# Kernel optimization log

Hardware: AMD Instinct MI355X
Metric: run time of the kernel (lower is better)

The kernel has to match this reference:

```python
"""One inference step of a hybrid streaming encoder trunk (DEPTH layers) for two request groups sharing the same weights.

Each layer: RMSNorm -> ONE combined input projection whose columns are partitioned among three parallel head groups
(A: Griffin RG-LRU with width-4 causal conv and GeLU gate branch, B: gated linear attention (GLA, chunked, low-rank gate),
C: Mamba-2 SSD with grouped B/C, causal conv on x/B/C, SiLU gate) -> concat -> ONE output projection -> residual;
RMSNorm -> gated MLP with causal width-3 depthwise conv on the gate branch -> residual;
per-layer input embedding p[i] projected to D_MODEL, times a sigmoid gate from the (normalised) residual -> residual.
Final RMSNorm. All mixers are per-frame causal (hence chunk-causal). No positional encoding.

Inputs: x_prompt (BATCH,SEQ,D_MODEL), x_sample (DEC_BATCH,DEC_SEQ,D_MODEL),
  state_lru_conv (DEPTH,DEC_BATCH,3,D_LRU), state_lru_h (DEPTH,DEC_BATCH,D_LRU),
  state_gla (DEPTH,DEC_BATCH,GLA_HEADS,GLA_DK,GLA_DV), state_ssd_conv (DEPTH,DEC_BATCH,3,SSD_XBC),
  state_ssd (DEPTH,DEC_BATCH,SSD_HEADS,SSD_HEAD_DIM,SSD_STATE), state_ffn_conv (DEPTH,DEC_BATCH,2,D_FF),
  p_prompt (DEPTH,BATCH,SEQ,256), p_sample (DEPTH,DEC_BATCH,DEC_SEQ,256), then weights (leading DEPTH axis).
Output tuple:
  y_prompt (BATCH,SEQ,D_MODEL), y_sample (DEC_BATCH,DEC_SEQ,D_MODEL),
  prompt states (leading DEPTH,BATCH): lru_conv (..,3,D_LRU), lru_h (..,D_LRU), gla (..,GLA_HEADS,GLA_DK,GLA_DV),
    ssd_conv (..,3,SSD_XBC), ssd (..,SSD_HEADS,SSD_HEAD_DIM,SSD_STATE), ffn_conv (..,2,D_FF),
  sample states (leading DEPTH,DEC_BATCH) in the same six layouts.
"""
import math
import jax
import jax.numpy as jnp
from jax import lax
import numpy as np

D_MODEL = 1024
BATCH = 2
SEQ = 8192
DEPTH = 2
DEC_BATCH = 8
DEC_SEQ = 64

CHUNK = 64
EPS = 1e-6
D_PLE = 256
D_FF = 3072
FFN_CONV = 3
D_LRU = 512
LRU_HEADS = 8
LRU_HEAD_DIM = D_LRU // LRU_HEADS
LRU_CONV = 4
LRU_C = 8.0
GLA_HEADS = 4
GLA_DK = 64
GLA_DV = 128
GLA_KEY = GLA_HEADS * GLA_DK
GLA_VAL = GLA_HEADS * GLA_DV
GLA_RANK = 16
GLA_TAU = 16.0
SSD_HEADS = 8
SSD_HEAD_DIM = 64
SSD_INNER = SSD_HEADS * SSD_HEAD_DIM
SSD_GROUPS = 2
SSD_STATE = 128
SSD_CONV = 4
SSD_XBC = SSD_INNER + 2 * SSD_GROUPS * SSD_STATE
D_MIX = D_LRU + GLA_VAL + SSD_INNER
IN_WIDTHS = (D_LRU, D_LRU, GLA_KEY, GLA_KEY, GLA_VAL, GLA_VAL, GLA_RANK, SSD_INNER, SSD_XBC, SSD_HEADS)
D_IN = D_LRU * 2 + GLA_KEY * 2 + GLA_VAL * 2 + GLA_RANK + SSD_INNER + SSD_XBC + SSD_HEADS


def rmsnorm(x, g):
    xf = x.astype(jnp.float32)
    y = xf * lax.rsqrt(jnp.mean(xf * xf, axis=-1, keepdims=True) + EPS)
    return (y * g.astype(jnp.float32)).astype(x.dtype)


def causal_dwconv(x, buf, w, b):
    T = x.shape[1]
    width = w.shape[0]
    xp = jnp.concatenate([buf.astype(x.dtype), x], axis=1)
    y = b
    for j in range(width):
        y = y + xp[:, j:j + T] * w[j]
    return y, xp[:, T:].astype(buf.dtype)


def _linear_combine(left, right):
    a1, b1 = left
    a2, b2 = right
    return a1 * a2, a2 * b1 + b2


def rglru_mixer(xb, gb, conv_buf, h0, conv_w, conv_b, w_r, b_r, w_i, b_i, lam):
    """Griffin recurrent block: conv -> RG-LRU, times GeLU gate branch."""
    B, T, _ = xb.shape
    f32 = jnp.float32
    xc, new_buf = causal_dwconv(xb, conv_buf, conv_w, conv_b)
    xh = xc.reshape(B, T, LRU_HEADS, LRU_HEAD_DIM)
    r = jax.nn.sigmoid((jnp.einsum('bthi,hij->bthj', xh, w_r).reshape(B, T, D_LRU) + b_r).astype(f32))
    i_g = jax.nn.sigmoid((jnp.einsum('bthi,hij->bthj', xh, w_i).reshape(B, T, D_LRU) + b_i).astype(f32))
    log_a = -LRU_C * jax.nn.softplus(-lam.astype(f32)) * r
    a = jnp.exp(log_a)
    u = jnp.sqrt(-jnp.expm1(2.0 * log_a)) * (i_g * xc.astype(f32))
    u = u.at[:, 0].add(a[:, 0] * h0.astype(f32))
    _, h = lax.associative_scan(_linear_combine, (a, u), axis=1)
    y = h * jax.nn.gelu(gb.astype(f32), approximate=True)
    return y.astype(xb.dtype), new_buf, h[:, -1].astype(h0.dtype)


def gla_mixer(q, k, v, g, lr, S0, w_lr, b_lr, norm_g):
    """Gated linear attention: S_t = diag(alpha_t) S_{t-1} + k_t^T v_t ; o_t = q_t S_t (chunked, per-token causal)."""
    B, T, _ = q.shape
    L = min(CHUNK, T)
    N = T // L
    f32 = jnp.float32
    log_alpha = jax.nn.log_sigmoid((lr @ w_lr + b_lr).astype(f32)) / GLA_TAU
    shp_k = (B, N, L, GLA_HEADS, GLA_DK)
    qc = q.astype(f32).reshape(shp_k) * (GLA_DK ** -0.5)
    kc = k.astype(f32).reshape(shp_k)
    vc = v.astype(f32).reshape(B, N, L, GLA_HEADS, GLA_DV)
    cum = jnp.cumsum(log_alpha.reshape(shp_k), axis=2)
    last = cum[:, :, -1]
    q_dec = qc * jnp.exp(cum)
    k_inv = kc * jnp.exp(-cum)
    k_end = kc * jnp.exp(last[:, :, None] - cum)
    mask = jnp.tril(jnp.ones((L, L), dtype=bool))
    scores = jnp.where(mask, jnp.einsum('bnihd,bnjhd->bnhij', q_dec, k_inv), 0.0)
    o_intra = jnp.einsum('bnhij,bnjhe->bnihe', scores, vc)
    dS = jnp.einsum('bnjhd,bnjhe->bnhde', k_end, vc)

    def step(S, inp):
        dec, ds = inp
        return dec[..., None] * S + ds, S

    S_last, S_prev = lax.scan(step, S0.astype(f32), (jnp.moveaxis(jnp.exp(last), 1, 0), jnp.moveaxis(dS, 1, 0)))
    S_prev = jnp.moveaxis(S_prev, 0, 1)
    o = o_intra + jnp.einsum('bnihd,bnhde->bnihe', q_dec, S_prev)
    o = o * lax.rsqrt(jnp.mean(o * o, axis=-1, keepdims=True) + EPS)
    o = o.reshape(B, T, GLA_VAL) * norm_g.astype(f32)
    o = o * jax.nn.silu(g.astype(f32))
    return o.astype(q.dtype), S_last.astype(S0.dtype)


def ssd_mixer(z, xbc, dt_raw, conv_buf, S0, conv_w, conv_b, dt_bias, a_log, d_skip, norm_g):
    """Mamba-2 SSD: h_t = exp(dt_t A) h_{t-1} + dt_t x_t B_t^T ; y_t = h_t C_t + D x_t (chunked, per-token causal)."""
    B, T, _ = z.shape
    L = min(CHUNK, T)
    N = T // L
    f32 = jnp.float32
    xbc_c, new_buf = causal_dwconv(xbc, conv_buf, conv_w, conv_b)
    xbc_c = jax.nn.silu(xbc_c.astype(f32))
    xs, Bm, Cm = jnp.split(xbc_c, [SSD_INNER, SSD_INNER + SSD_GROUPS * SSD_STATE], axis=-1)
    rep = SSD_HEADS // SSD_GROUPS
    xh = xs.reshape(B, N, L, SSD_HEADS, SSD_HEAD_DIM)
    Bh = jnp.repeat(Bm.reshape(B, T, SSD_GROUPS, SSD_STATE), rep, axis=2).reshape(B, N, L, SSD_HEADS, SSD_STATE)
    Ch = jnp.repeat(Cm.reshape(B, T, SSD_GROUPS, SSD_STATE), rep, axis=2).reshape(B, N, L, SSD_HEADS, SSD_STATE)
    dt = jax.nn.softplus(dt_raw.astype(f32) + dt_bias.astype(f32)).reshape(B, N, L, SSD_HEADS)
    dA = dt * -jnp.exp(a_log.astype(f32))
    cum = jnp.cumsum(dA, axis=2)
    last = cum[:, :, -1]
    cum_h = jnp.moveaxis(cum, 2, 3)
    seg = cum_h[..., :, None] - cum_h[..., None, :]
    mask = jnp.tril(jnp.ones((L, L), dtype=bool))
    decay = jnp.where(mask, jnp.exp(jnp.where(mask, seg, 0.0)), 0.0)
    scores = jnp.einsum('bnihs,bnjhs->bnhij', Ch, Bh) * decay * jnp.moveaxis(dt, 2, 3)[..., None, :]
    y = jnp.einsum('bnhij,bnjhp->bnihp', scores, xh)
    w_end = jnp.exp(last[:, :, None] - cum) * dt
    dS = jnp.einsum('bnjh,bnjhs,bnjhp->bnhps', w_end, Bh, xh)

    def step(S, inp):
        dec, ds = inp
        return dec[..., None, None] * S + ds, S

    S_last, S_prev = lax.scan(step, S0.astype(f32), (jnp.moveaxis(jnp.exp(last), 1, 0), jnp.moveaxis(dS, 1, 0)))
    S_prev = jnp.moveaxis(S_prev, 0, 1)
    y = y + jnp.einsum('bnihs,bnhps->bnihp', Ch, S_prev) * jnp.exp(cum)[..., None]
    y = y + d_skip.astype(f32)[:, None] * xh
    y = y.reshape(B, T, SSD_INNER) * jax.nn.silu(z.astype(f32))
    y = rmsnorm(y, norm_g)
    return y.astype(z.dtype), new_buf, S_last.astype(S0.dtype)


def conv_ffn(xn, buf, w_gate, w_up, conv_w, conv_b, w_down):
    """Gated MLP with causal depthwise conv (width 3) on the gate branch before GeLU."""
    g, new_buf = causal_dwconv(xn @ w_gate, buf, conv_w, conv_b)
    return (jax.nn.gelu(g, approximate=True) * (xn @ w_up)) @ w_down, new_buf


def run_trunk(x, p, lru_conv, lru_h, gla_S, ssd_conv, ssd_S, ffn_conv, weights):
    (norm_mix, w_in, lru_conv_w, lru_conv_b, lru_w_r, lru_b_r, lru_w_i, lru_b_i, lru_lambda,
     gla_w_lr, gla_b_lr, gla_norm, ssd_conv_w, ssd_conv_b, ssd_dt_bias, ssd_a_log, ssd_d, ssd_norm,
     w_out, norm_ffn, ffn_w_gate, ffn_w_up, ffn_conv_w, ffn_conv_b, ffn_w_down,
     norm_ple, ple_w_gate, ple_w_proj, norm_final) = weights
    offsets = np.cumsum(IN_WIDTHS)[:-1].tolist()
    n_lc, n_lh, n_gs, n_sc, n_ss, n_fc = [], [], [], [], [], []
    for i in range(DEPTH):
        xn = rmsnorm(x, norm_mix[i])
        (a_x, a_g, b_q, b_k, b_v, b_g, b_lr, c_z, c_xbc, c_dt) = jnp.split(xn @ w_in[i], offsets, axis=-1)
        ya, nbuf_a, nh_a = rglru_mixer(a_x, a_g, lru_conv[i], lru_h[i], lru_conv_w[i], lru_conv_b[i],
                                       lru_w_r[i], lru_b_r[i], lru_w_i[i], lru_b_i[i], lru_lambda[i])
        yb, nS_b = gla_mixer(b_q, b_k, b_v, b_g, b_lr, gla_S[i], gla_w_lr[i], gla_b_lr[i], gla_norm[i])
        yc, nbuf_c, nS_c = ssd_mixer(c_z, c_xbc, c_dt, ssd_conv[i], ssd_S[i], ssd_conv_w[i], ssd_conv_b[i],
                                     ssd_dt_bias[i], ssd_a_log[i], ssd_d[i], ssd_norm[i])
        x = x + jnp.concatenate([ya, yb, yc], axis=-1) @ w_out[i]
        f, nbuf_f = conv_ffn(rmsnorm(x, norm_ffn[i]), ffn_conv[i], ffn_w_gate[i], ffn_w_up[i],
                             ffn_conv_w[i], ffn_conv_b[i], ffn_w_down[i])
        x = x + f
        gate = jax.nn.sigmoid(rmsnorm(x, norm_ple[i]) @ ple_w_gate[i])
        x = x + gate * (p[i] @ ple_w_proj[i])
        n_lc.append(nbuf_a)
        n_lh.append(nh_a)
        n_gs.append(nS_b)
        n_sc.append(nbuf_c)
        n_ss.append(nS_c)
        n_fc.append(nbuf_f)
    y = rmsnorm(x, norm_final)
    return (y, jnp.stack(n_lc), jnp.stack(n_lh), jnp.stack(n_gs), jnp.stack(n_sc), jnp.stack(n_ss), jnp.stack(n_fc))


def setup_inputs(seed: int = 0) -> dict:
    key = jax.random.key(seed)
    keys = jax.random.split(key, 48)
    counter = [0]

    def nk():
        counter[0] += 1
        return keys[counter[0] - 1]

    def normal(shape, scale):
        return jax.random.normal(nk(), shape, jnp.float32) * scale

    def gain(shape):
        return 1.0 + normal(shape, 0.02)

    a_pow = jax.random.uniform(nk(), (DEPTH, D_LRU), jnp.float32, 0.9, 0.999)
    sig = a_pow ** (1.0 / LRU_C)
    dt0 = jnp.exp(jax.random.uniform(nk(), (DEPTH, SSD_HEADS), jnp.float32, math.log(1e-3), math.log(1e-1)))
    return {
        "x_prompt": normal((BATCH, SEQ, D_MODEL), 1.0),
        "x_sample": normal((DEC_BATCH, DEC_SEQ, D_MODEL), 1.0),
        "state_lru_conv": normal((DEPTH, DEC_BATCH, LRU_CONV - 1, D_LRU), 1.0),
        "state_lru_h": normal((DEPTH, DEC_BATCH, D_LRU), 0.5),
        "state_gla": normal((DEPTH, DEC_BATCH, GLA_HEADS, GLA_DK, GLA_DV), 0.1),
        "state_ssd_conv": normal((DEPTH, DEC_BATCH, SSD_CONV - 1, SSD_XBC), 1.0),
        "state_ssd": normal((DEPTH, DEC_BATCH, SSD_HEADS, SSD_HEAD_DIM, SSD_STATE), 0.1),
        "state_ffn_conv": normal((DEPTH, DEC_BATCH, FFN_CONV - 1, D_FF), 1.0),
        "p_prompt": normal((DEPTH, BATCH, SEQ, D_PLE), 1.0),
        "p_sample": normal((DEPTH, DEC_BATCH, DEC_SEQ, D_PLE), 1.0),
        "norm_mix": gain((DEPTH, D_MODEL)),
        "w_in": normal((DEPTH, D_MODEL, D_IN), D_MODEL ** -0.5),
        "lru_conv_w": normal((DEPTH, LRU_CONV, D_LRU), LRU_CONV ** -0.5),
        "lru_conv_b": normal((DEPTH, D_LRU), 0.01),
        "lru_w_r": normal((DEPTH, LRU_HEADS, LRU_HEAD_DIM, LRU_HEAD_DIM), LRU_HEAD_DIM ** -0.5),
        "lru_b_r": normal((DEPTH, D_LRU), 0.01),
        "lru_w_i": normal((DEPTH, LRU_HEADS, LRU_HEAD_DIM, LRU_HEAD_DIM), LRU_HEAD_DIM ** -0.5),
        "lru_b_i": normal((DEPTH, D_LRU), 0.01),
        "lru_lambda": jnp.log(sig) - jnp.log1p(-sig),
        "gla_w_lr": normal((DEPTH, GLA_RANK, GLA_KEY), GLA_RANK ** -0.5),
        "gla_b_lr": normal((DEPTH, GLA_KEY), 0.1),
        "gla_norm": gain((DEPTH, GLA_VAL)),
        "ssd_conv_w": normal((DEPTH, SSD_CONV, SSD_XBC), SSD_CONV ** -0.5),
        "ssd_conv_b": normal((DEPTH, SSD_XBC), 0.01),
        "ssd_dt_bias": dt0 + jnp.log(-jnp.expm1(-dt0)),
        "ssd_a_log": jnp.log(jax.random.uniform(nk(), (DEPTH, SSD_HEADS), jnp.float32, 1.0, 16.0)),
        "ssd_d": gain((DEPTH, SSD_HEADS)),
        "ssd_norm": gain((DEPTH, SSD_INNER)),
        "w_out": normal((DEPTH, D_MIX, D_MODEL), D_MIX ** -0.5),
        "norm_ffn": gain((DEPTH, D_MODEL)),
        "ffn_w_gate": normal((DEPTH, D_MODEL, D_FF), D_MODEL ** -0.5),
        "ffn_w_up": normal((DEPTH, D_MODEL, D_FF), D_MODEL ** -0.5),
        "ffn_conv_w": normal((DEPTH, FFN_CONV, D_FF), FFN_CONV ** -0.5),
        "ffn_conv_b": normal((DEPTH, D_FF), 0.01),
        "ffn_w_down": normal((DEPTH, D_FF, D_MODEL), D_FF ** -0.5),
        "norm_ple": gain((DEPTH, D_MODEL)),
        "ple_w_gate": normal((DEPTH, D_MODEL, D_MODEL), D_MODEL ** -0.5),
        "ple_w_proj": normal((DEPTH, D_PLE, D_MODEL), D_PLE ** -0.5),
        "norm_final": gain((D_MODEL,)),
    }


def reference(x_prompt, x_sample, state_lru_conv, state_lru_h, state_gla, state_ssd_conv, state_ssd, state_ffn_conv,
              p_prompt, p_sample, norm_mix, w_in, lru_conv_w, lru_conv_b, lru_w_r, lru_b_r, lru_w_i, lru_b_i,
              lru_lambda, gla_w_lr, gla_b_lr, gla_norm, ssd_conv_w, ssd_conv_b, ssd_dt_bias, ssd_a_log, ssd_d,
              ssd_norm, w_out, norm_ffn, ffn_w_gate, ffn_w_up, ffn_conv_w, ffn_conv_b, ffn_w_down, norm_ple,
              ple_w_gate, ple_w_proj, norm_final):
    weights = (norm_mix, w_in, lru_conv_w, lru_conv_b, lru_w_r, lru_b_r, lru_w_i, lru_b_i, lru_lambda,
               gla_w_lr, gla_b_lr, gla_norm, ssd_conv_w, ssd_conv_b, ssd_dt_bias, ssd_a_log, ssd_d, ssd_norm,
               w_out, norm_ffn, ffn_w_gate, ffn_w_up, ffn_conv_w, ffn_conv_b, ffn_w_down,
               norm_ple, ple_w_gate, ple_w_proj, norm_final)
    bp = x_prompt.shape[0]
    dt = x_prompt.dtype
    (y_prompt, p_lru_conv, p_lru_h, p_gla, p_ssd_conv, p_ssd, p_ffn_conv) = run_trunk(
        x_prompt, p_prompt,
        jnp.zeros((DEPTH, bp, LRU_CONV - 1, D_LRU), dt),
        jnp.zeros((DEPTH, bp, D_LRU), dt),
        jnp.zeros((DEPTH, bp, GLA_HEADS, GLA_DK, GLA_DV), dt),
        jnp.zeros((DEPTH, bp, SSD_CONV - 1, SSD_XBC), dt),
        jnp.zeros((DEPTH, bp, SSD_HEADS, SSD_HEAD_DIM, SSD_STATE), dt),
        jnp.zeros((DEPTH, bp, FFN_CONV - 1, D_FF), dt),
        weights)
    (y_sample, s_lru_conv, s_lru_h, s_gla, s_ssd_conv, s_ssd, s_ffn_conv) = run_trunk(
        x_sample, p_sample, state_lru_conv, state_lru_h, state_gla, state_ssd_conv, state_ssd, state_ffn_conv,
        weights)
    return (y_prompt, y_sample, p_lru_conv, p_lru_h, p_gla, p_ssd_conv, p_ssd, p_ffn_conv,
            s_lru_conv, s_lru_h, s_gla, s_ssd_conv, s_ssd, s_ffn_conv)
```

## Files before the change

kernel.hip:

```cpp
#include <hip/hip_runtime.h>
#include <cstdio>
#include <cstdint>

#define DI __device__ __forceinline__
#define LAS __attribute__((address_space(3)))
typedef unsigned short bf16_t;
typedef short bf16x8 __attribute__((ext_vector_type(8)));
typedef short s16x4 __attribute__((ext_vector_type(4)));
typedef float f32x4 __attribute__((ext_vector_type(4)));
typedef float f32x2 __attribute__((ext_vector_type(2)));
typedef unsigned u32x4 __attribute__((ext_vector_type(4)));
typedef unsigned u32x2 __attribute__((ext_vector_type(2)));

#ifndef MK_PER_PHASE
#define MK_PER_PHASE 0
#endif

constexpr int DEPTH = 2, D = 1024, MP = 16384, MS = 512, M = MP + MS;
constexpr int DIN = 4120, DINP = 4352, DFF = 3072, DMIX = 1536, DPLE = 256;
constexpr int NCH = M / 64;
constexpr float EPS = 1e-6f;
constexpr int PC_AX = 0, PC_BQ = 512, PC_BK = 768, PC_BV = 1024, PC_BLR = 1536, PC_XBC = 1552, PC_DT = 2576, PC_PAD = 2584, PC_Y = 2816, PC_AG = 2816, PC_BG = 3328, PC_CZ = 3840;

enum { I_XP = 0, I_XS, I_SLC, I_SLH, I_SG, I_SSC, I_SS, I_SFC, I_PP, I_PS, I_NMIX, I_WIN, I_LCW, I_LCB, I_LWR, I_LBR, I_LWI, I_LBI, I_LAM, I_GWLR, I_GBLR, I_GNORM,
       I_SCW, I_SCB, I_SDTB, I_SALOG, I_SD, I_SNORM, I_WOUT, I_NFFN, I_WG, I_WU, I_FCW, I_FCB, I_WD, I_NPLE, I_PWG, I_PWP, I_NFIN, N_IN };
constexpr size_t O_Y = 0;
constexpr size_t O_PLC = (size_t)M * D;
constexpr size_t O_PLH = O_PLC + 2 * 2 * 3 * 512;
constexpr size_t O_PG = O_PLH + 2 * 2 * 512;
constexpr size_t O_PSC = O_PG + 2 * 2 * 4 * 64 * 128;
constexpr size_t O_PS = O_PSC + 2 * 2 * 3 * 1024;
constexpr size_t O_PFC = O_PS + 2 * 2 * 8 * 64 * 128;
constexpr size_t O_SLC = O_PFC + 2 * 2 * 2 * 3072;
constexpr size_t O_SLH = O_SLC + 2 * 8 * 3 * 512;
constexpr size_t O_SG = O_SLH + 2 * 8 * 512;
constexpr size_t O_SSC = O_SG + 2 * 8 * 4 * 64 * 128;
constexpr size_t O_SS = O_SSC + 2 * 8 * 3 * 1024;
constexpr size_t O_SFC = O_SS + 2 * 8 * 8 * 64 * 128;
constexpr size_t O_END = O_SFC + 2 * 8 * 2 * 3072;

constexpr size_t MiB = 1u << 20;
constexpr size_t al4k(size_t x) { return (x + 4095) & ~(size_t)4095; }
constexpr int XB_PAD = 256;
constexpr int XB_ROWS = XB_PAD + M + 128;
constexpr size_t WS_CTL = 0, CTL_ZERO_BYTES = 64 * 1024;
constexpr size_t WS_WIN = al4k(WS_CTL + CTL_ZERO_BYTES);
constexpr size_t WS_WOUT = al4k(WS_WIN + (size_t)DINP * D * 2);
constexpr size_t WS_WGU = al4k(WS_WOUT + (size_t)D * DMIX * 2);
constexpr size_t WS_WD = al4k(WS_WGU + (size_t)2 * DFF * D * 2);
constexpr size_t WS_WPG = al4k(WS_WD + (size_t)D * DFF * 2);
constexpr size_t WS_WPP = al4k(WS_WPG + (size_t)D * D * 2);
constexpr size_t WS_LRUW = al4k(WS_WPP + (size_t)D * DPLE * 2);
constexpr size_t WS_RSS = al4k(WS_LRUW + (size_t)DEPTH * 2 * 8 * 4096 * 2);
constexpr size_t WS_RSSN = al4k(WS_RSS + (size_t)XB_ROWS * 64);
constexpr size_t WS_PSS = al4k(WS_RSSN + (size_t)XB_ROWS * 64);
constexpr size_t WS_LRUS = al4k(WS_PSS + (size_t)M * 64);
constexpr size_t WS_DEC = al4k(WS_LRUS + (size_t)3 * NCH * 512 * 4);
constexpr size_t WS_PB = al4k(WS_DEC + (size_t)(64 * 4 * 64 + 64 * 8) * 4);
constexpr size_t WS_XB = al4k(WS_PB + (size_t)M * DPLE * 2);
constexpr size_t WS_DS = al4k(WS_XB + (size_t)XB_ROWS * D * 2);
constexpr size_t WS_XBN = WS_DS;
constexpr size_t WS_R = al4k(WS_DS + (size_t)M * D * 2);
constexpr size_t WS_PPO = WS_R + 100 * MiB;
constexpr size_t WS_END = WS_R + (size_t)M * DINP * 2;
static_assert(WS_END <= 256 * MiB, "workspace");
static_assert((size_t)64 * 12 * 8192 * 4 <= (size_t)M * D * 2, "DS fits the XBN slot");
static_assert((size_t)M * DFF * 2 <= 100 * MiB && WS_PPO + (size_t)M * D * 2 <= WS_END, "overlay");

DI float bf2f(bf16_t b) { return __uint_as_float(((unsigned)b) << 16); }
DI unsigned f2bf(float f) { unsigned u = __float_as_uint(f); return (u + 0x7fffu + ((u >> 16) & 1u)) >> 16; }
DI unsigned pk2(float lo, float hi) { return f2bf(lo) | (f2bf(hi) << 16); }
DI float sigm(float x) { return __builtin_amdgcn_rcpf(1.f + __expf(-x)); }
DI float silu_f(float x) { return x * __builtin_amdgcn_rcpf(1.f + __expf(-x)); }
DI float gelu_t(float x) { const float u = 1.5957691216f * (x + 0.044715f * x * x * x); return x * __builtin_amdgcn_rcpf(1.f + __expf(-u)); }
DI float softplus_f(float x) { return fmaxf(x, 0.f) + log1pf(__expf(-fabsf(x))); }
DI float logsig_f(float x) { return fminf(x, 0.f) - log1pf(__expf(-fabsf(x))); }
template <int CTRL> DI float dpp_ror(float x) { return __builtin_bit_cast(float, __builtin_amdgcn_update_dpp(0, __builtin_bit_cast(int, x), CTRL, 0xf, 0xf, false)); }
DI void unpack8(const u32x4 v, float (&o)[8]) {
#pragma unroll
    for (int i = 0; i < 4; ++i) { o[2 * i] = __uint_as_float(v[i] << 16); o[2 * i + 1] = __uint_as_float(v[i] & 0xffff0000u); }
}
DI u32x4 pack8(const float (&o)[8]) { u32x4 r; r.x = pk2(o[0], o[1]); r.y = pk2(o[2], o[3]); r.z = pk2(o[4], o[5]); r.w = pk2(o[6], o[7]); return r; }
DI int lane_id() { int l; asm volatile("v_mbcnt_lo_u32_b32 %0, -1, 0\n\tv_mbcnt_hi_u32_b32 %0, -1, %0" : "=v"(l)); return l; }
#define LDS_WAIT() asm volatile("s_waitcnt lgkmcnt(0)" ::: "memory")
#define VM_WAIT() asm volatile("s_waitcnt vmcnt(0)" ::: "memory")

namespace pg8 {
constexpr int BM = 256, BK = 64, HALF = 128, HTB = HALF * BK * 2, STAGE_BYTES = 8 * HTB, NXCD = 8, WGM = 8;
__host__ __device__ __forceinline__ int lds_byte(int r, int c) { const int st = (r >> 4) * 2 + (c >> 5), rr = r & 15, cc = c & 31, ob = rr * 64 + cc * 2; return st * 1024 + (ob ^ (((ob >> 9) & 1) << 5)); }
__host__ __device__ __forceinline__ void stage_rc(int b, int& R, int& C) { const int st = b / 1024, sb = b % 1024, swz = sb ^ (((sb >> 9) & 1) << 5); R = (st >> 1) * 16 + swz / 64; C = (st & 1) * 32 + (swz % 64) / 2; }
__host__ __device__ __forceinline__ int perm32(int rho) { const int n = rho >> 4, i = rho & 15; return 8 * (i >> 2) + 4 * n + (i & 3); }

struct Unit { int pm, pn, arow; };
struct Gemm { const bf16_t* A; const bf16_t* Bt; int lda, ldb, K; };

struct StaticOrder {
    int nM, nN, nwg, G, c, shifted;
    __device__ void init(int nM_, int nN_, int G_, int c_, int shifted_) { nM = nM_; nN = nN_; nwg = nM * nN; G = G_; c = c_; shifted = shifted_; }
    __device__ bool next(int i, Unit& u) const {
        const long L = (long)i * G + c; if (L >= nwg) return false;
        int wgid = (int)L; { const int q = nwg / NXCD, r = nwg % NXCD, xcd = wgid % NXCD, off = wgid / NXCD; wgid = (xcd < r ? xcd * (q + 1) : r * (q + 1) + (xcd - r) * q) + off; }
        const int nig = WGM * nN, gid = wgid / nig, fm = gid * WGM, gsz = (nM - fm) < WGM ? (nM - fm) : WGM;
        u.pm = fm + ((wgid % nig) % gsz); u.pn = (wgid % nig) / gsz; u.arow = shifted ? 254 * u.pm - 2 : 256 * u.pm; return true;
    }
};
DI unsigned cvt_pk_bf16(float lo, float hi) { unsigned r; asm volatile("v_cvt_pk_bf16_f32 %0, %1, %2" : "=v"(r) : "v"(lo), "v"(hi)); return r; }

template <class Epi, class Sched>
DI void gemm_phase(LAS unsigned char* lds, const Gemm g, const Sched& S, const Epi& E, int wid) {
    const int lane = lane_id(), tid = wid * 64 + lane, wr = wid >> 2, wc = wid & 3, fr = lane & 15, fq = lane >> 4;
    const int K = g.K, nt = K / BK;
    unsigned voffA[2], voffB[2];
#pragma unroll
    for (int i = 0; i < 2; ++i) { int R, C; stage_rc(tid * 16 + i * 8192, R, C); const int Rb = Epi::PERM ? ((R & ~31) + perm32(R & 31)) : R;
        voffA[i] = (unsigned)(R * g.lda + C) * 2u; voffB[i] = (unsigned)(Rb * g.ldb + C) * 2u; }
    const size_t kstep = (size_t)(BK * 2);
    const size_t hstepA = (size_t)HALF * g.lda * 2, hstepB = (size_t)HALF * g.ldb * 2;
    const unsigned ldsw = (unsigned)wid * 1024u;
    const int aoff = lds_byte(wr * 64 + fr, fq * 8), boff = lds_byte(wc * 32 + fr, fq * 8);
#define PG8_SA(b, h) (((b) * 2 + (h)) * HTB)
#define PG8_SB(b, h) ((4 + (b) * 2 + (h)) * HTB)
#define PG8_STAGE(bufoff, gbase, voff) do { _Pragma("unroll") for (int _i = 0; _i < 2; ++_i) \
        __builtin_amdgcn_global_load_lds((const unsigned*)((const char*)(gbase) + (voff)[_i]), (LAS unsigned*)(lds + (bufoff) + ldsw + _i * 8192), 16, 0, 0); } while (0)
#define PG8_LDA(dst, b, h) do { _Pragma("unroll") for (int m = 0; m < 4; ++m) _Pragma("unroll") for (int k = 0; k < 2; ++k) dst[m][k] = *(const LAS bf16x8*)(lds + PG8_SA(b, h) + aoff + m * 2048 + k * 1024); } while (0)
#define PG8_LDB(dst, b, h) do { _Pragma("unroll") for (int n = 0; n < 2; ++n) _Pragma("unroll") for (int k = 0; k < 2; ++k) dst[n][k] = *(const LAS bf16x8*)(lds + PG8_SB(b, h) + boff + n * 2048 + k * 1024); } while (0)
#define PG8_MMA(ai, bj, At, Bt) do { __builtin_amdgcn_s_setprio(1); _Pragma("unroll") for (int m = 0; m < 4; ++m) _Pragma("unroll") for (int n = 0; n < 2; ++n) _Pragma("unroll") for (int k = 0; k < 2; ++k) \
        acc[ai][bj][m][n] = __builtin_amdgcn_mfma_f32_16x16x32_bf16(Bt[n][k], At[m][k], acc[ai][bj][m][n], 0, 0, 0); __builtin_amdgcn_s_setprio(0); } while (0)
#define PG8_WAIT_V(n) asm volatile("s_waitcnt vmcnt(" #n ")" ::: "memory")
#define PG8_WAIT_L(n) asm volatile("s_waitcnt lgkmcnt(" #n ")" ::: "memory")
#define PG8_BAR __builtin_amdgcn_s_barrier()
#define PG8_SCHED __builtin_amdgcn_sched_barrier(0)
    Unit cur, nxt; int ui = 0;
    if (!S.next(0, cur)) return;
    f32x4 acc[2][2][4][2];
#pragma unroll
    for (int a = 0; a < 2; ++a)
#pragma unroll
        for (int b = 0; b < 2; ++b)
#pragma unroll
            for (int m = 0; m < 4; ++m)
#pragma unroll
                for (int n = 0; n < 2; ++n) acc[a][b][m][n] = (f32x4){0.f, 0.f, 0.f, 0.f};
    bf16x8 At[4][2], B0[2][2], B1[2][2];
    const char* cA = (const char*)g.A + (long)cur.arow * g.lda * 2; const char* cB = (const char*)g.Bt + (size_t)cur.pn * 256 * g.ldb * 2;
    PG8_STAGE(PG8_SB(0, 0), cB, voffB); PG8_STAGE(PG8_SB(0, 1), cB + hstepB, voffB); PG8_STAGE(PG8_SA(0, 0), cA, voffA); PG8_STAGE(PG8_SA(0, 1), cA + hstepA, voffA);
    if (wr == 1) PG8_BAR;
    PG8_WAIT_V(2); PG8_BAR;
    PG8_STAGE(PG8_SB(1, 0), cB + kstep, voffB); PG8_STAGE(PG8_SA(1, 0), cA + kstep, voffA); PG8_STAGE(PG8_SB(1, 1), cB + hstepB + kstep, voffB);
    PG8_WAIT_V(6); PG8_BAR;
    for (;;) {
        const bool has_next = S.next(ui + 1, nxt);
        const char* nA = has_next ? (const char*)g.A + (long)nxt.arow * g.lda * 2 : cA; const char* nB = has_next ? (const char*)g.Bt + (size_t)nxt.pn * 256 * g.ldb * 2 : cB;
#pragma unroll 1
        for (int t = 0; t < nt; t += 2) {
            const bool last = (t == nt - 2);
            const char* a1 = cA + (size_t)(t + 1) * kstep;
            const char* a2 = last ? nA : cA + (size_t)(t + 2) * kstep; const char* b2 = last ? nB : cB + (size_t)(t + 2) * kstep;
            const char* a3 = a2 + kstep; const char* b3 = b2 + kstep;
            PG8_LDB(B0, 0, 0); PG8_LDB(B1, 0, 1); PG8_SCHED; PG8_LDA(At, 0, 0); PG8_STAGE(PG8_SA(1, 1), a1 + hstepA, voffA);
            PG8_WAIT_V(8); PG8_WAIT_L(0); PG8_BAR; PG8_MMA(0, 0, At, B0); PG8_MMA(0, 1, At, B1); PG8_BAR; PG8_SCHED;
            PG8_LDA(At, 0, 1); PG8_STAGE(PG8_SB(0, 0), b2, voffB); PG8_STAGE(PG8_SB(0, 1), b2 + hstepB, voffB); PG8_STAGE(PG8_SA(0, 0), a2, voffA);
            PG8_WAIT_V(8); PG8_WAIT_L(0); PG8_BAR; PG8_MMA(1, 0, At, B0); PG8_MMA(1, 1, At, B1); PG8_BAR; PG8_SCHED;
            PG8_LDB(B0, 1, 0); PG8_LDB(B1, 1, 1); PG8_SCHED; PG8_LDA(At, 1, 0); PG8_STAGE(PG8_SA(0, 1), a2 + hstepA, voffA);
            PG8_WAIT_V(8); PG8_WAIT_L(0); PG8_BAR; PG8_MMA(0, 0, At, B0); PG8_MMA(0, 1, At, B1); PG8_BAR; PG8_SCHED;
            PG8_LDA(At, 1, 1); PG8_STAGE(PG8_SB(1, 0), b3, voffB); PG8_STAGE(PG8_SB(1, 1), b3 + hstepB, voffB); PG8_STAGE(PG8_SA(1, 0), a3, voffA);
            PG8_WAIT_V(8); PG8_WAIT_L(0); PG8_BAR; PG8_MMA(1, 0, At, B0); PG8_MMA(1, 1, At, B1); PG8_BAR; PG8_SCHED;
        }
        if (wr == 0) PG8_BAR;
        { const int l2 = lane_id(); E(acc, cur, wr, wc, l2 & 15, l2 >> 4, lds); }
        if (!has_next) break;
#pragma unroll
        for (int a = 0; a < 2; ++a)
#pragma unroll
            for (int b = 0; b < 2; ++b)
#pragma unroll
                for (int m = 0; m < 4; ++m)
#pragma unroll
                    for (int n = 0; n < 2; ++n) acc[a][b][m][n] = (f32x4){0.f, 0.f, 0.f, 0.f};
        cur = nxt; cA = nA; cB = nB; ++ui;
        if (wr == 1) PG8_BAR;
    }
    PG8_WAIT_V(0);
    PG8_BAR;
#undef PG8_SA
#undef PG8_SB
#undef PG8_STAGE
#undef PG8_LDA
#undef PG8_LDB
#undef PG8_MMA
#undef PG8_WAIT_V
#undef PG8_WAIT_L
#undef PG8_BAR
#undef PG8_SCHED
}
}

#define XB_TMO      128
#define XB_XCNT(j)  (256  + 64 * (j))
#define XB_XSUB(j)  (1280 + 64 * (j))
#define XB_XGEN(j)  (2304 + 64 * (j))
#define XB_TOP      3328
#define XB_TOPGEN   3392
#define XCD_BAR_WORDS 3456
#define XB_SPIN_CAP (1u << 18)
DI unsigned xb_ld(unsigned* p)              { return __hip_atomic_load(p, __ATOMIC_RELAXED, __HIP_MEMORY_SCOPE_AGENT); }
DI unsigned xb_add(unsigned* p, unsigned v) { return __hip_atomic_fetch_add(p, v, __ATOMIC_RELAXED, __HIP_MEMORY_SCOPE_AGENT); }
DI unsigned xb_xcc_id() { return (unsigned)__builtin_amdgcn_s_getreg((3 << 11) | 20) & 0xFu; }
#define XB_SPIN(cond, bar) do { unsigned _sp = 0; while (cond) { __builtin_amdgcn_s_sleep(1); \
    if ((++_sp & 255u) == 0u) { if (xb_ld(&(bar)[XB_TMO])) break; if (_sp > XB_SPIN_CAP) { atomicAdd(&(bar)[XB_TMO], 1u); break; } } } } while (0)
struct XcdBarrier { unsigned* bar; unsigned x; volatile LAS unsigned* st; };
DI XcdBarrier xcd_barrier_post(unsigned* bar, volatile LAS unsigned* st, bool t0) {
    XcdBarrier b; b.bar = bar; b.x = xb_xcc_id(); b.st = st;
    if (t0) (void)xb_add(&bar[XB_XCNT(b.x)], 1u);
    return b;
}
DI void xcd_barrier_complete(unsigned* bar, unsigned x, unsigned& nloc, unsigned& nx) {
    const unsigned G = gridDim.x * gridDim.y * gridDim.z;
    unsigned sum, cnt, mine, sp = 0u;
    for (;;) {
        sum = 0u; cnt = 0u; mine = 0u;
#pragma unroll
        for (unsigned j = 0; j < 16; ++j) { const unsigned c = xb_ld(&bar[XB_XCNT(j)]); sum += c; cnt += (c > 0u) ? 1u : 0u; mine = (j == x) ? c : mine; }
        if (sum == G) break;
        __builtin_amdgcn_s_sleep(1);
        if ((++sp & 255u) == 0u) { if (xb_ld(&bar[XB_TMO])) break; if (sp > XB_SPIN_CAP) { atomicAdd(&bar[XB_TMO], 1u); break; } }
    }
    nloc = mine > 0u ? mine : 1u; nx = cnt > 0u ? cnt : 1u;
}
DI void xcd_barrier(const XcdBarrier& b, bool t0) {
    asm volatile("s_waitcnt vmcnt(0)" ::: "memory");
    __syncthreads();
    if (t0) {
        unsigned* bar = b.bar;
        __builtin_amdgcn_s_waitcnt(0);
        unsigned nloc = b.st[0], nx = b.st[1];
        if (nloc == 0u) { xcd_barrier_complete(bar, b.x, nloc, nx); b.st[0] = nloc; b.st[1] = nx; }
        const unsigned old = xb_add(&bar[XB_XSUB(b.x)], 1u);
        const unsigned gen = old / nloc;
        if (old + 1u == (gen + 1u) * nloc) {
            __builtin_amdgcn_fence(__ATOMIC_RELEASE, "agent");
            asm volatile("s_waitcnt vmcnt(0)" ::: "memory");
            const unsigned og = xb_add(&bar[XB_TOP], 1u);
            const unsigned tg = og / nx;
            if (og + 1u == (tg + 1u) * nx) xb_add(&bar[XB_TOPGEN], 1u);
            else XB_SPIN(xb_ld(&bar[XB_TOPGEN]) == tg, bar);
            __builtin_amdgcn_fence(__ATOMIC_ACQUIRE, "agent");
            xb_add(&bar[XB_XGEN(b.x)], 1u);
            asm volatile("s_waitcnt vmcnt(0)" ::: "memory");
        } else {
            XB_SPIN(xb_ld(&bar[XB_XGEN(b.x)]) == gen, bar);
            __builtin_amdgcn_fence(__ATOMIC_ACQUIRE, "agent");
            asm volatile("s_waitcnt vmcnt(0)" ::: "memory");
        }
    }
    __syncthreads();
}

constexpr int NWAVES = 8;
constexpr int RING_BYTES = 131072;
constexpr int XG_OFF = RING_BYTES;
constexpr int MISC_OFF = RING_BYTES + 8192;
constexpr int LDS_BYTES = 147456;

struct Args { const float* in[N_IN]; float* out; unsigned char* ws; int ph_lo, ph_hi, use_bar, pad; };

struct Ctx {
    LAS unsigned char* lds;
    const float* const* in; float* out; unsigned char* ws;
    int tid, lane, wave, G, vcu;
};
#define OPAQUE_CTX(C) do { asm volatile("" : "+v"((C).tid), "+v"((C).lane)); asm volatile("" : "+s"((C).wave), "+s"((C).vcu)); } while (0)
DI bf16_t* wsb(const Ctx& F, size_t off) { return (bf16_t*)(F.ws + off); }
DI float* wsf(const Ctx& F, size_t off) { return (float*)(F.ws + off); }

DI bool chunk_first(int c) { return c == 0 || c == 128 || c >= 256; }
DI bool chunk_last(int c) { return c == 127 || c >= 255; }
DI int chunk_seq(int c) { return c < 128 ? 0 : (c < 256 ? 1 : c - 254); }
DI float* st_out(const Ctx& F, size_t offp, size_t offs, int layer, int seq, int per) {
    return seq < 2 ? F.out + offp + (size_t)(layer * 2 + seq) * per : F.out + offs + (size_t)(layer * 8 + (seq - 2)) * per;
}

DI float wave_sum(float v) {
#pragma unroll
    for (int o = 1; o < 64; o <<= 1) v += __shfl_xor(v, o);
    return v;
}
DI int win_dst(int n) {
    if (n < 512) return PC_AX + n;
    if (n < 1024) return PC_AG + (n - 512);
    if (n < 1280) return PC_BQ + (n - 1024);
    if (n < 1536) return PC_BK + (n - 1280);
    if (n < 2048) return PC_BV + (n - 1536);
    if (n < 2560) return PC_BG + (n - 2048);
    if (n < 2576) return PC_BLR + (n - 2560);
    if (n < 3088) return PC_CZ + (n - 2576);
    if (n < 4112) return PC_XBC + (n - 3088);
    return PC_DT + (n - 4112);
}
DI int map_row(int mode, int n) {
    if (mode == 1) return win_dst(n);
    if (mode == 2) return 256 * (n >> 7) + (n & 127);
    if (mode == 3) return 256 * (n >> 7) + 128 + (n & 127);
    return n;
}
DI void tr_item(const float* W, int K, int N, bf16_t* WT, int mode, const float* g, LAS float* scr, int item, int lane) {
    const int nblk = (N + 31) / 32, kb = item / nblk, nb = item % nblk, k0 = 64 * kb, n0 = 32 * nb;
#pragma unroll 8
    for (int i = 0; i < 32; ++i) { const int kk = 2 * i + (lane >> 5), n = n0 + (lane & 31); float v = n < N ? W[(size_t)(k0 + kk) * N + n] : 0.f; if (g) v *= g[k0 + kk]; scr[kk * 33 + (lane & 31)] = v; }
    LDS_WAIT();
    const int c = lane & 7;
#pragma unroll
    for (int j = 0; j < 4; ++j) { const int n = (lane >> 3) + 8 * j; const LAS float* s = scr + (8 * c) * 33 + n;
        u32x4 o; o.x = pk2(s[0 * 33], s[1 * 33]); o.y = pk2(s[2 * 33], s[3 * 33]); o.z = pk2(s[4 * 33], s[5 * 33]); o.w = pk2(s[6 * 33], s[7 * 33]);
        if (n0 + n < N) *(u32x4*)(WT + (size_t)map_row(mode, n0 + n) * K + k0 + 8 * c) = o; }
    LDS_WAIT();
}
DI void convert_set(const Ctx& F, int layer, int which, int wgi, int nwg) {
    LAS float* scr = (LAS float*)(F.lds + F.wave * 16384);
    const int gw = wgi * NWAVES + F.wave, NGW = nwg * NWAVES;
    int base = 0;
#define CONV_MAT(cond, Wp, K_, N_, WTp, mode_, gp) if (cond) { const int ni = ((K_) / 64) * (((N_) + 31) / 32); \
        for (int it = gw - base; it < ni; it += NGW) { if (it >= 0) tr_item(Wp, K_, N_, WTp, mode_, gp, scr, it, F.lane); } base = (base + ni) % NGW; }
    CONV_MAT(which & 1, F.in[I_WIN] + (size_t)layer * D * DIN, D, DIN, wsb(F, WS_WIN), 1, F.in[I_NMIX] + layer * D)
    CONV_MAT(which & 2, F.in[I_WOUT] + (size_t)layer * DMIX * D, DMIX, D, wsb(F, WS_WOUT), 0, (const float*)nullptr)
    CONV_MAT(which & 4, F.in[I_WG] + (size_t)layer * D * DFF, D, DFF, wsb(F, WS_WGU), 2, F.in[I_NFFN] + layer * D)
    CONV_MAT(which & 4, F.in[I_WU] + (size_t)layer * D * DFF, D, DFF, wsb(F, WS_WGU), 3, F.in[I_NFFN] + layer * D)
    CONV_MAT(which & 8, F.in[I_WD] + (size_t)layer * DFF * D, DFF, D, wsb(F, WS_WD), 0, (const float*)nullptr)
    CONV_MAT(which & 16, F.in[I_PWG] + (size_t)layer * D * D, D, D, wsb(F, WS_WPG), 0, F.in[I_NPLE] + layer * D)
    CONV_MAT(which & 32, F.in[I_PWP] + (size_t)layer * DPLE * D, DPLE, D, wsb(F, WS_WPP), 0, (const float*)nullptr)
    if (which & 128) {
        for (int it = gw; it < DEPTH * 2 * 8 * 2; it += NGW) { const int mat = it >> 1, sub = it & 1, l = mat >> 4, ri = (mat >> 3) & 1, h = mat & 7;
            tr_item(F.in[ri ? I_LWI : I_LWR] + (size_t)(l * 8 + h) * 4096, 64, 64, wsb(F, WS_LRUW) + (size_t)((l * 2 + ri) * 8 + h) * 4096, 0, nullptr, scr, sub, F.lane); }
    }
#undef CONV_MAT
    if (which & 1) {
        u32x4* z = (u32x4*)(wsb(F, WS_WIN) + (size_t)PC_PAD * D); const int n16 = (PC_Y - PC_PAD) * D * 2 / 16;
        u32x4 zv = (u32x4){0u, 0u, 0u, 0u}; asm volatile("" : "+v"(zv));
        for (int i = wgi * 512 + F.tid; i < n16; i += nwg * 512) z[i] = zv;
    }
    if (which & 64) {
        const float* pp = F.in[I_PP] + (size_t)layer * MP * DPLE; const float* ps = F.in[I_PS] + (size_t)layer * MS * DPLE; bf16_t* pb = wsb(F, WS_PB);
        const int n8 = M * DPLE / 8;
        for (int i = wgi * 512 + F.tid; i < n8; i += nwg * 512) { const size_t e = (size_t)i * 8; const float* src = e < (size_t)MP * DPLE ? pp + e : ps + (e - (size_t)MP * DPLE);
            const f32x4 a = *(const f32x4*)src, b = *(const f32x4*)(src + 4); u32x4 o; o.x = pk2(a.x, a.y); o.y = pk2(a.z, a.w); o.z = pk2(b.x, b.y); o.w = pk2(b.z, b.w); *(u32x4*)(pb + e) = o; }
    }
}
DI void p0_rows(const Ctx& F) {
    const int gw = F.vcu * NWAVES + F.wave, NGW = F.G * NWAVES;
    bf16_t* xb = wsb(F, WS_XBN); float* rss = wsf(F, WS_RSSN) + (size_t)XB_PAD * 16;
    for (int m = gw; m < M; m += NGW) {
        const float* xr = m < MP ? F.in[I_XP] + (size_t)m * D : F.in[I_XS] + (size_t)(m - MP) * D;
        const f32x4* x4 = (const f32x4*)xr + F.lane; f32x4 v[4]; float s = 0.f;
#pragma unroll
        for (int j = 0; j < 4; ++j) { v[j] = x4[64 * j]; s += (v[j].x * v[j].x + v[j].y * v[j].y) + (v[j].z * v[j].z + v[j].w * v[j].w); }
        s = wave_sum(s);
        u32x2* o8 = (u32x2*)(xb + (size_t)m * D) + F.lane;
#pragma unroll
        for (int j = 0; j < 4; ++j) { u32x2 w; w.x = pk2(v[j].x, v[j].y); w.y = pk2(v[j].z, v[j].w); o8[64 * j] = w; }
        if (F.lane < 16) rss[(size_t)m * 16 + F.lane] = F.lane == 0 ? s : 0.f;
    }
}

DI float row_rstd(const float* rss, long row) {
    const f32x4* p = (const f32x4*)(rss + row * 16); const f32x4 a = p[0], b = p[1], c = p[2], d = p[3];
    const float s = ((a.x + a.y) + (a.z + a.w)) + ((b.x + b.y) + (b.z + b.w)) + ((c.x + c.y) + (c.z + c.w)) + ((d.x + d.y) + (d.z + d.w));
    return rsqrtf(fmaxf(s, 0.f) * (1.f / D) + EPS);
}
DI float row_rstd_q(const float* rss, long row, int fq) {
    const f32x4 a = *(const f32x4*)(rss + row * 16 + 4 * fq); float s = (a.x + a.y) + (a.z + a.w);
    s += __shfl_xor(s, 16); s += __shfl_xor(s, 32);
    return rsqrtf(fmaxf(s, 0.f) * (1.f / D) + EPS);
}
struct EpiProj {
    static constexpr bool PERM = true;
    bf16_t* O; const float* rss;
    DI void operator()(const f32x4 (&acc)[2][2][4][2], const pg8::Unit& u, int wr, int wc, int fr_, int fq_, LAS unsigned char*) const {
        int fr = fr_, fq = fq_; asm volatile("" : "+v"(fr), "+v"(fq));
        const int row0 = u.arow + wr * 64 + fr, col0 = u.pn * 256 + wc * 32 + 8 * fq;
#pragma unroll
        for (int ai = 0; ai < 2; ++ai)
#pragma unroll
            for (int m = 0; m < 4; ++m) { const int r = row0 + ai * 128 + m * 16; const float rs = row_rstd_q(rss, r, fq); bf16_t* rowp = O + (size_t)r * DINP + col0;
#pragma unroll
                for (int bj = 0; bj < 2; ++bj) { const f32x4 v0 = acc[ai][bj][m][0] * rs, v1 = acc[ai][bj][m][1] * rs;
                    u32x4 w; w.x = pg8::cvt_pk_bf16(v0[0], v0[1]); w.y = pg8::cvt_pk_bf16(v0[2], v0[3]); w.z = pg8::cvt_pk_bf16(v1[0], v1[1]); w.w = pg8::cvt_pk_bf16(v1[2], v1[3]);
                    *(u32x4*)(rowp + bj * 128) = w; } }
    }
};
struct EpiRes {
    static constexpr bool PERM = false;
    const float* xin_p; const float* xin_s; float* xout; bf16_t* xb; float* rss; bool dry;
    DI void operator()(const f32x4 (&acc)[2][2][4][2], const pg8::Unit& u, int wr, int wc, int fr_, int fq_, LAS unsigned char*) const {
        int fr = fr_, fq = fq_; asm volatile("" : "+v"(fr), "+v"(fq));
        const int row0 = u.arow + wr * 64 + fr, col0 = u.pn * 256 + wc * 32 + 4 * fq;
#pragma unroll
        for (int ai = 0; ai < 2; ++ai)
#pragma unroll
            for (int m = 0; m < 4; ++m) { const int r = row0 + ai * 128 + m * 16; const size_t off = (size_t)r * D + col0;
                const float* xi = r < MP ? xin_p + off : xin_s + (off - (size_t)MP * D);
                float ss = 0.f;
#pragma unroll
                for (int bj = 0; bj < 2; ++bj)
#pragma unroll
                    for (int n = 0; n < 2; ++n) { const int co = bj * 128 + n * 16;
                        const f32x4 xn = *(const f32x4*)(xi + co) + acc[ai][bj][m][n]; if (!dry) *(f32x4*)(xout + off + co) = xn;
                        u32x2 w; w.x = pg8::cvt_pk_bf16(xn[0], xn[1]); w.y = pg8::cvt_pk_bf16(xn[2], xn[3]); if (!dry) *(u32x2*)(xb + off + co) = w;
                        ss += (xn[0] * xn[0] + xn[1] * xn[1]) + (xn[2] * xn[2] + xn[3] * xn[3]); }
                ss += __shfl_xor(ss, 16); ss += __shfl_xor(ss, 32);
                if (fq == 0 && !dry) rss[(size_t)r * 16 + u.pn * 4 + wc] = ss;
                asm volatile("" ::: "memory"); }
    }
};
struct EpiPle {
    static constexpr bool PERM = false;
    const float* xin; float* xout; bf16_t* xb; const float* rss_in; float* rss_out; const bf16_t* pp; bool dry;
    DI void operator()(const f32x4 (&acc)[2][2][4][2], const pg8::Unit& u, int wr, int wc, int fr_, int fq_, LAS unsigned char*) const {
        int fr = fr_, fq = fq_; asm volatile("" : "+v"(fr), "+v"(fq));
        const int row0 = u.arow + wr * 64 + fr, col0 = u.pn * 256 + wc * 32 + 4 * fq;
#pragma unroll
        for (int ai = 0; ai < 2; ++ai)
#pragma unroll
            for (int m = 0; m < 4; ++m) { const int r = row0 + ai * 128 + m * 16; const size_t off = (size_t)r * D + col0;
                const float rs = row_rstd_q(rss_in, r, fq); float ss = 0.f;
#pragma unroll
                for (int bj = 0; bj < 2; ++bj)
#pragma unroll
                    for (int n = 0; n < 2; ++n) { const int co = bj * 128 + n * 16; f32x4 f = acc[ai][bj][m][n];
                        const u32x2 pw = *(const u32x2*)(pp + off + co);
                        f[0] = sigm(f[0] * rs) * __uint_as_float(pw.x << 16); f[1] = sigm(f[1] * rs) * __uint_as_float(pw.x & 0xffff0000u);
                        f[2] = sigm(f[2] * rs) * __uint_as_float(pw.y << 16); f[3] = sigm(f[3] * rs) * __uint_as_float(pw.y & 0xffff0000u);
                        const f32x4 xn = *(const f32x4*)(xin + off + co) + f; if (!dry) *(f32x4*)(xout + off + co) = xn;
                        u32x2 w; w.x = pg8::cvt_pk_bf16(xn[0], xn[1]); w.y = pg8::cvt_pk_bf16(xn[2], xn[3]); if (!dry) *(u32x2*)(xb + off + co) = w;
                        ss += (xn[0] * xn[0] + xn[1] * xn[1]) + (xn[2] * xn[2] + xn[3] * xn[3]); }
                ss += __shfl_xor(ss, 16); ss += __shfl_xor(ss, 32);
                if (fq == 0 && !dry) rss_out[(size_t)r * 16 + u.pn * 4 + wc] = ss;
                asm volatile("" ::: "memory"); }
    }
};
struct EpiPP {
    static constexpr bool PERM = false;
    bf16_t* pp;
    DI void operator()(const f32x4 (&acc)[2][2][4][2], const pg8::Unit& u, int wr, int wc, int fr_, int fq_, LAS unsigned char*) const {
        int fr = fr_, fq = fq_; asm volatile("" : "+v"(fr), "+v"(fq));
        const int row0 = u.arow + wr * 64 + fr, col0 = u.pn * 256 + wc * 32 + 4 * fq;
#pragma unroll
        for (int ai = 0; ai < 2; ++ai)
#pragma unroll
            for (int m = 0; m < 4; ++m) { const size_t off = (size_t)(row0 + ai * 128 + m * 16) * D + col0;
#pragma unroll
                for (int bj = 0; bj < 2; ++bj)
#pragma unroll
                    for (int n = 0; n < 2; ++n) { const f32x4 f = acc[ai][bj][m][n]; u32x2 w; w.x = pg8::cvt_pk_bf16(f[0], f[1]); w.y = pg8::cvt_pk_bf16(f[2], f[3]); *(u32x2*)(pp + off + bj * 128 + n * 16) = w; } }
    }
};
struct EpiFfn {
    static constexpr bool PERM = true;
    bf16_t* H; const float* rss; const float* cw; const float* cb; const float* st_in; float* st_p; float* st_s;
    DI void operator()(f32x4 (&acc)[2][2][4][2], const pg8::Unit& u, int wr, int wc, int fr_, int fq_, LAS unsigned char* lds) const {
        int fr = fr_, fq = fq_; asm volatile("" : "+v"(fr), "+v"(fq));
        const int lane = fr + 16 * fq;
        const int gc0 = u.pn * 128 + wc * 32 + 8 * fq;
        LAS float* XG = (LAS float*)(lds + XG_OFF);
#pragma unroll
        for (int ai = 0; ai < 2; ++ai)
#pragma unroll
            for (int m = 0; m < 4; ++m) { const float rs = row_rstd_q(rss, (long)u.arow + ai * 128 + wr * 64 + m * 16 + fr, fq);
#pragma unroll
                for (int bj = 0; bj < 2; ++bj)
#pragma unroll
                    for (int n = 0; n < 2; ++n) acc[ai][bj][m][n] *= rs;
                asm volatile("" : "+v"(acc[ai][0][m][0]), "+v"(acc[ai][0][m][1]), "+v"(acc[ai][1][m][0]), "+v"(acc[ai][1][m][1]) :: "memory"); }
        if (fr >= 14) {
#pragma unroll
            for (int ai = 0; ai < 2; ++ai)
#pragma unroll
                for (int n = 0; n < 2; ++n) *(LAS f32x4*)(XG + ((2 * ai + wr) * 2 + (fr - 14)) * 128 + wc * 32 + 8 * fq + 4 * n) = acc[ai][0][3][n];
        }
        LDS_WAIT(); __builtin_amdgcn_s_barrier(); asm volatile("" ::: "memory");
#pragma unroll
        for (int n = 0; n < 2; ++n) {
            const int gc = gc0 + 4 * n;
            const f32x4 w0 = *(const f32x4*)(cw + gc), w1 = *(const f32x4*)(cw + DFF + gc), w2 = *(const f32x4*)(cw + 2 * DFF + gc), bb = *(const f32x4*)(cb + gc);
#pragma unroll
            for (int ai = 0; ai < 2; ++ai) {
                f32x4 pr1, pr2;
                const int pb = 2 * ai + wr - 1;
                if (pb >= 0) { pr1 = *(const LAS f32x4*)(XG + (pb * 2 + 1) * 128 + wc * 32 + 8 * fq + 4 * n);
                               pr2 = *(const LAS f32x4*)(XG + (pb * 2 + (fr & 1)) * 128 + wc * 32 + 8 * fq + 4 * n); }
                else { pr1 = (f32x4){0.f, 0.f, 0.f, 0.f}; pr2 = pr1; }
#pragma unroll
                for (int m = 0; m < 4; ++m) {
                    const int j = ai * 128 + wr * 64 + m * 16 + fr; const long r = (long)u.arow + j;
                    int t, seq; if (r < MP) { t = (int)r & 8191; seq = (int)(r >> 13); } else { t = (int)(r - MP) & 63; seq = 2 + (int)((r - MP) >> 6); }
                    const int T = r < MP ? 8192 : 64;
                    const bool valid = j >= 2 && r < M;
                    const f32x4 cur = acc[ai][0][m][n]; f32x4 r1, r2;
#pragma unroll
                    for (int i = 0; i < 4; ++i) { r1[i] = dpp_ror<0x121>(cur[i]); r2[i] = dpp_ror<0x122>(cur[i]); }
                    f32x4 p1 = fr >= 1 ? r1 : pr1, p2 = fr >= 2 ? r2 : pr2;
                    pr1 = r1; pr2 = r2;
                    if (valid && t < 2) {
                        const f32x4 z = (f32x4){0.f, 0.f, 0.f, 0.f}; f32x4 s0 = z, s1 = z;
                        if (seq >= 2) { const float* sp = st_in + (size_t)(seq - 2) * 2 * DFF + gc; s0 = *(const f32x4*)sp; s1 = *(const f32x4*)(sp + DFF); }
                        if (t == 0) { p1 = s1; p2 = s0; } else { p2 = s1; }
                    }
                    const f32x4 gpre = bb + w0 * p2 + w1 * p1 + w2 * cur; const f32x4 up = acc[ai][1][m][n];
                    const float h0 = gelu_t(gpre[0]) * up[0], h1 = gelu_t(gpre[1]) * up[1], h2 = gelu_t(gpre[2]) * up[2], h3 = gelu_t(gpre[3]) * up[3];
                    if (valid) { u32x2 hw; hw.x = pg8::cvt_pk_bf16(h0, h1); hw.y = pg8::cvt_pk_bf16(h2, h3); *(u32x2*)(H + (size_t)r * DFF + gc) = hw;
                        if (t >= T - 2) { float* so = (seq < 2 ? st_p + (size_t)seq * 2 * DFF : st_s + (size_t)(seq - 2) * 2 * DFF) + (size_t)(t - (T - 2)) * DFF + gc; *(f32x4*)so = cur; } }
                    asm volatile("" ::: "memory");
                }
            }
        }
    }
};

DI bf16x8 frag_row(const LAS unsigned char* img, int pitch, int row0, int k0, int lane) {
    return *(const LAS bf16x8*)(img + (row0 + (lane & 15)) * pitch + (k0 + 8 * (lane >> 4)) * 2);
}
DI bf16x8 frag_tr(const LAS unsigned char* img, int pitch, int k0, int n0, int lane) {
    const int g = lane >> 4, i = lane & 15, q = i >> 2, p = i & 3;
    const LAS unsigned char* a = img + (k0 + 8 * g + q) * pitch + (n0 + 4 * p) * 2;
    const s16x4 lo = __builtin_amdgcn_ds_read_tr16_b64_v4i16((LAS s16x4*)a);
    const s16x4 hi = __builtin_amdgcn_ds_read_tr16_b64_v4i16((LAS s16x4*)(a + 4 * pitch));
    return __builtin_shufflevector(lo, hi, 0, 1, 2, 3, 4, 5, 6, 7);
}
#define MFMA16(a, b, c) __builtin_amdgcn_mfma_f32_16x16x32_bf16((a), (b), (c), 0, 0, 0)
DI void st_bf16(LAS unsigned char* img, int pitch, int row, int col, float v) { *(LAS bf16_t*)(img + row * pitch + col * 2) = (bf16_t)f2bf(v); }
DI float ld_bf16(const LAS unsigned char* img, int pitch, int row, int col) { return bf2f(*(const LAS bf16_t*)(img + row * pitch + col * 2)); }

template <bool SSD> struct LAT {
    static constexpr int DA = SSD ? 128 : 64, DB = SSD ? 64 : 128;
    static constexpr int PA = (DA + 8) * 2, PV = (DB + 8) * 2, PPI = 144, PS = (DB + 8) * 2;
    static constexpr int O_QD = 0, O_KI = O_QD + 64 * PA, O_KE = O_KI + 64 * PA, O_VV = O_KE + 64 * PA, O_P = O_VV + 64 * PV, O_SB = O_P + 64 * PPI, O_TAB = O_SB + DA * PS;
    static constexpr int NT_O = DB / 32;
};
template <bool SSD> DI void la_mt_nt(int T, int& mt, int& nt) { if (SSD) { mt = T >> 2; nt = T & 3; } else { mt = T >> 3; nt = T & 7; } }

template <bool SSD> DI void la_state_update(LAS unsigned char* lds, f32x4 (&S)[4], int w, int lane) {
    typedef LAT<SSD> L; const LAS float* tab = (const LAS float*)(lds + L::O_TAB); const int q = lane >> 4;
#pragma unroll
    for (int x = 0; x < 4; ++x) { int mt, nt; la_mt_nt<SSD>(4 * w + x, mt, nt);
        if (SSD) { const float d = tab[256]; S[x] *= d; }
        else {
#pragma unroll
            for (int r = 0; r < 4; ++r) S[x][r] *= tab[1536 + 16 * mt + 4 * q + r]; }
#pragma unroll
        for (int ks = 0; ks < 2; ++ks) { const bf16x8 a = frag_tr(lds + L::O_KE, L::PA, 32 * ks, 16 * mt, lane); const bf16x8 b = frag_tr(lds + L::O_VV, L::PV, 32 * ks, 16 * nt, lane); S[x] = MFMA16(a, b, S[x]); }
    }
}
template <bool SSD> DI void la_write_sb(LAS unsigned char* lds, const f32x4 (&S)[4], int w, int lane) {
    typedef LAT<SSD> L; const int q = lane >> 4, c = lane & 15;
#pragma unroll
    for (int x = 0; x < 4; ++x) { int mt, nt; la_mt_nt<SSD>(4 * w + x, mt, nt);
#pragma unroll
        for (int r = 0; r < 4; ++r) st_bf16(lds + L::O_SB, L::PS, 16 * mt + 4 * q + r, 16 * nt + c, S[x][r]); }
}
template <bool SSD> DI void la_compute_p(LAS unsigned char* lds, int w, int lane) {
    typedef LAT<SSD> L; const LAS float* tab = (const LAS float*)(lds + L::O_TAB); const int q = lane >> 4, c = lane & 15, mt = w >> 1;
#pragma unroll
    for (int x = 0; x < 2; ++x) { const int nt = (w & 1) * 2 + x; f32x4 acc = {0.f, 0.f, 0.f, 0.f};
#pragma unroll
        for (int ks = 0; ks < L::DA / 32; ++ks) { const bf16x8 a = frag_row(lds + L::O_QD, L::PA, 16 * mt, 32 * ks, lane); const bf16x8 b = frag_row(lds + L::O_KI, L::PA, 16 * nt, 32 * ks, lane); acc = MFMA16(a, b, acc); }
        const int j = 16 * nt + c;
#pragma unroll
        for (int r = 0; r < 4; ++r) { const int i = 16 * mt + 4 * q + r; float v = acc[r];
            if (SSD) v *= __expf(tab[64 + i] - tab[64 + j]) * tab[j];
            v = (j > i) ? 0.f : v; st_bf16(lds + L::O_P, L::PPI, i, j, v); }
    }
}
template <bool SSD> DI void la_compute_out(LAS unsigned char* lds, f32x4 (&o1)[LAT<SSD>::NT_O], f32x4 (&o2)[LAT<SSD>::NT_O], int w, int lane) {
    typedef LAT<SSD> L; const int mt = w >> 1;
#pragma unroll
    for (int x = 0; x < L::NT_O; ++x) { const int nt = (w & 1) * L::NT_O + x; f32x4 a1 = {0.f, 0.f, 0.f, 0.f}, a2 = {0.f, 0.f, 0.f, 0.f};
#pragma unroll
        for (int ks = 0; ks < 2; ++ks) { const bf16x8 a = frag_row(lds + L::O_P, L::PPI, 16 * mt, 32 * ks, lane); const bf16x8 b = frag_tr(lds + L::O_VV, L::PV, 32 * ks, 16 * nt, lane); a1 = MFMA16(a, b, a1); }
#pragma unroll
        for (int ks = 0; ks < L::DA / 32; ++ks) { const bf16x8 a = frag_row(lds + L::O_QD, L::PA, 16 * mt, 32 * ks, lane); const bf16x8 b = frag_tr(lds + L::O_SB, L::PS, 32 * ks, 16 * nt, lane); a2 = MFMA16(a, b, a2); }
        o1[x] = a1; o2[x] = a2; }
}
DI void la_store_ds(float* ds, const f32x4 (&S)[4], int w, int lane) {
#pragma unroll
    for (int x = 0; x < 4; ++x)
#pragma unroll
        for (int r = 0; r < 4; ++r) ds[((4 * w + x) * 4 + r) * 64 + lane] = S[x][r];
}
DI void la_load_ds(const float* ds, f32x4 (&S)[4], int w, int lane) {
#pragma unroll
    for (int x = 0; x < 4; ++x)
#pragma unroll
        for (int r = 0; r < 4; ++r) S[x][r] = ds[((4 * w + x) * 4 + r) * 64 + lane];
}

struct GlaCoef { float wlr[16]; float blr; };
DI float gla_stage(const Ctx& F, int layer, int h, int chunk, const GlaCoef& cf) {
    typedef LAT<false> L; LAS unsigned char* lds = F.lds; LAS float* tab = (LAS float*)(lds + L::O_TAB);
    const bf16_t* proj = wsb(F, WS_R); const int row0 = 64 * chunk, d = F.lane, w = F.wave;
    if (F.tid < 128) { const int t = F.tid >> 1, half = F.tid & 1; const u32x4 v = *(const u32x4*)(proj + (size_t)(row0 + t) * DINP + PC_BLR + 8 * half); float f[8]; unpack8(v, f);
#pragma unroll
        for (int i = 0; i < 8; ++i) tab[t * 16 + 8 * half + i] = f[i]; }
#pragma unroll
    for (int i = 0; i < 2; ++i) { const int idx = F.tid + 512 * i, t = idx >> 4, c16 = idx & 15;
        *(LAS u32x4*)(lds + L::O_VV + t * L::PV + c16 * 16) = *(const u32x4*)(proj + (size_t)(row0 + t) * DINP + PC_BV + 128 * h + 8 * c16); }
    float qv[8], kv[8];
#pragma unroll
    for (int i = 0; i < 8; ++i) { const size_t ro = (size_t)(row0 + 8 * w + i) * DINP; qv[i] = bf2f(proj[ro + PC_BQ + 64 * h + d]); kv[i] = bf2f(proj[ro + PC_BK + 64 * h + d]); }
    __syncthreads();
    float pre[8]; float run = 0.f;
#pragma unroll
    for (int i = 0; i < 8; ++i) { const int t = 8 * w + i; float z = cf.blr;
#pragma unroll
        for (int r = 0; r < 16; ++r) z += tab[t * 16 + r] * cf.wlr[r];
        run += logsig_f(z) * (1.f / 16.f); pre[i] = run; }
    tab[1024 + w * 64 + d] = run;
    __syncthreads();
    float off = 0.f, last = 0.f;
#pragma unroll
    for (int ww = 0; ww < 8; ++ww) { const float tv = tab[1024 + ww * 64 + d]; last += tv; if (ww < w) off += tv; }
#pragma unroll
    for (int i = 0; i < 8; ++i) { const int t = 8 * w + i; const float cum = off + pre[i];
        st_bf16(lds + L::O_QD, L::PA, t, d, qv[i] * 0.125f * __expf(cum)); st_bf16(lds + L::O_KI, L::PA, t, d, kv[i] * __expf(-cum)); st_bf16(lds + L::O_KE, L::PA, t, d, kv[i] * __expf(last - cum)); }
    if (w == 0) tab[1536 + d] = __expf(last);
    __syncthreads();
    return last;
}
DI float ssd_stage(const Ctx& F, int layer, int h, int chunk) {
    typedef LAT<true> L; LAS unsigned char* lds = F.lds; LAS float* tab = (LAS float*)(lds + L::O_TAB);
    const bf16_t* proj = wsb(F, WS_R); const int row0 = 64 * chunk, g = h >> 2; const bool first = chunk_first(chunk);
    float xr[11][8]; int cidx = 0, rg = 0, ch = 0;
    if (F.tid < 320) { cidx = F.tid % 40; rg = F.tid / 40;
        ch = cidx < 8 ? 64 * h + 8 * cidx : (cidx < 24 ? 512 + 128 * g + 8 * (cidx - 8) : 768 + 128 * g + 8 * (cidx - 24));
#pragma unroll
        for (int i = 0; i < 11; ++i) { const int tt = 8 * rg - 3 + i;
            if (tt >= 0 || !first) { const u32x4 v = *(const u32x4*)(proj + (size_t)(row0 + tt) * DINP + PC_XBC + ch); unpack8(v, xr[i]); }
            else if (chunk >= 256) { const float* sp = F.in[I_SSC] + ((size_t)(layer * 8 + (chunk - 256)) * 3 + (tt + 3)) * 1024 + ch; const f32x4 a = *(const f32x4*)sp, b = *(const f32x4*)(sp + 4);
                xr[i][0] = a.x; xr[i][1] = a.y; xr[i][2] = a.z; xr[i][3] = a.w; xr[i][4] = b.x; xr[i][5] = b.y; xr[i][6] = b.z; xr[i][7] = b.w; }
            else {
#pragma unroll
                for (int e = 0; e < 8; ++e) xr[i][e] = 0.f; }
        }
    }
    float last = 0.f;
    if (F.wave == 0) { const int t = F.lane; const float dtraw = bf2f(proj[(size_t)(row0 + t) * DINP + PC_DT + h]);
        const float dt = softplus_f(dtraw + F.in[I_SDTB][layer * 8 + h]); float cum = -dt * __expf(F.in[I_SALOG][layer * 8 + h]);
#pragma unroll
        for (int o = 1; o < 64; o <<= 1) { const float v = __shfl_up(cum, o); if (t >= o) cum += v; }
        last = __shfl(cum, 63);
        tab[t] = dt; tab[64 + t] = cum; tab[128 + t] = __expf(last - cum) * dt; tab[192 + t] = __expf(cum); if (t == 0) tab[256] = __expf(last); }
    __syncthreads();
    if (F.tid < 320) {
        const float* cwp = F.in[I_SCW] + (size_t)layer * 4 * 1024 + ch; const float* cbp = F.in[I_SCB] + layer * 1024 + ch;
        float wv[4][8], bv[8];
#pragma unroll
        for (int j = 0; j < 4; ++j) { const f32x4 a = *(const f32x4*)(cwp + j * 1024), b = *(const f32x4*)(cwp + j * 1024 + 4); wv[j][0] = a.x; wv[j][1] = a.y; wv[j][2] = a.z; wv[j][3] = a.w; wv[j][4] = b.x; wv[j][5] = b.y; wv[j][6] = b.z; wv[j][7] = b.w; }
        { const f32x4 a = *(const f32x4*)cbp, b = *(const f32x4*)(cbp + 4); bv[0] = a.x; bv[1] = a.y; bv[2] = a.z; bv[3] = a.w; bv[4] = b.x; bv[5] = b.y; bv[6] = b.z; bv[7] = b.w; }
#pragma unroll
        for (int r = 0; r < 8; ++r) { const int t = 8 * rg + r; float o[8];
#pragma unroll
            for (int e = 0; e < 8; ++e) { float v = bv[e];
#pragma unroll
                for (int j = 0; j < 4; ++j) v += wv[j][e] * xr[r + j][e];
                o[e] = silu_f(v); }
            if (cidx < 8) *(LAS u32x4*)(lds + L::O_VV + t * L::PV + cidx * 16) = pack8(o);
            else if (cidx < 24) { *(LAS u32x4*)(lds + L::O_KI + t * L::PA + (cidx - 8) * 16) = pack8(o); const float we = tab[128 + t];
#pragma unroll
                for (int e = 0; e < 8; ++e) o[e] *= we;
                *(LAS u32x4*)(lds + L::O_KE + t * L::PA + (cidx - 8) * 16) = pack8(o); }
            else *(LAS u32x4*)(lds + L::O_QD + t * L::PA + (cidx - 24) * 16) = pack8(o);
        }
    }
    __syncthreads();
    return last;
}

template <bool SSD> DI void la_pass_a(const Ctx& F0, int layer, int panel, int h) {
    Ctx F = F0; OPAQUE_CTX(F);
    LAS unsigned char* lds = F.lds; const int w = F.wave, lane = F.lane;
    f32x4 S[4];
#pragma unroll
    for (int x = 0; x < 4; ++x) S[x] = (f32x4){0.f, 0.f, 0.f, 0.f};
    GlaCoef cf; if (!SSD) {
#pragma unroll
        for (int r = 0; r < 16; ++r) cf.wlr[r] = F.in[I_GWLR][(size_t)(layer * 16 + r) * 256 + 64 * h + lane];
        cf.blr = F.in[I_GBLR][layer * 256 + 64 * h + lane]; }
    float lastsum = 0.f;
    const Ctx Fp = F;
#pragma unroll 1
    for (int cc = 0; cc < 4; ++cc) { const int chunk = 4 * panel + cc;
        Ctx F = Fp; { unsigned z_ = 0; asm volatile("" : "+s"(z_)); F.lds = Fp.lds + z_; } LAS unsigned char* lds = F.lds;
        float last; if (SSD) last = ssd_stage(F, layer, h, chunk); else last = gla_stage(F, layer, h, chunk, cf);
        lastsum += last;
        la_state_update<SSD>(lds, S, w, lane);
        __syncthreads();
    }
    const int hh = SSD ? 4 + h : h;
    la_store_ds(wsf(F, WS_DS) + ((size_t)panel * 12 + hh) * 8192, S, w, lane);
    float* dec = wsf(F, WS_DEC);
    if (w == 0) { if (SSD) { if (lane == 0) dec[64 * 4 * 64 + panel * 8 + h] = __expf(lastsum); } else dec[(panel * 4 + h) * 64 + lane] = __expf(lastsum); }
}

template <bool SSD> DI void la_pass_c(const Ctx& F0, int layer, int c0, int nc, int h, bool dry) {
    Ctx F = F0; OPAQUE_CTX(F);
    typedef LAT<SSD> L; LAS unsigned char* lds = F.lds; LAS float* tab = (LAS float*)(lds + L::O_TAB); const int w = F.wave, lane = F.lane, q = lane >> 4, c = lane & 15, mt = w >> 1;
    bf16_t* proj = wsb(F, WS_R);
    f32x4 S[4];
    GlaCoef cf; if (!SSD) {
#pragma unroll
        for (int r = 0; r < 16; ++r) cf.wlr[r] = F.in[I_GWLR][(size_t)(layer * 16 + r) * 256 + 64 * h + lane];
        cf.blr = F.in[I_GBLR][layer * 256 + 64 * h + lane]; }
    const int hh = SSD ? 4 + h : h;
    const Ctx Fp = F;
#pragma unroll 1
    for (int cc = 0; cc < nc; ++cc) { const int chunk = c0 + cc, row0 = 64 * chunk;
        Ctx F = Fp; { unsigned z_ = 0; asm volatile("" : "+s"(z_)); F.lds = Fp.lds + z_; } LAS unsigned char* lds = F.lds; LAS float* tab = (LAS float*)(lds + L::O_TAB);
        if (cc == 0 || chunk_first(chunk)) {
            if (chunk < 256) la_load_ds(wsf(F, WS_DS) + ((size_t)(chunk >> 2) * 12 + hh) * 8192, S, w, lane);
            else { const int b = chunk - 256;
#pragma unroll
                for (int x = 0; x < 4; ++x) { int smt, snt; la_mt_nt<SSD>(4 * w + x, smt, snt);
                    if (SSD) { const float* sp = F.in[I_SS] + ((size_t)((layer * 8 + b) * 8 + h) * 64 + 16 * snt + c) * 128 + 16 * smt + 4 * q; S[x] = *(const f32x4*)sp; }
                    else { const float* sp = F.in[I_SG] + ((size_t)((layer * 8 + b) * 4 + h) * 64 + 16 * smt + 4 * q) * 128 + 16 * snt + c;
#pragma unroll
                        for (int r = 0; r < 4; ++r) S[x][r] = sp[r * 128]; } } }
            la_write_sb<SSD>(lds, S, w, lane);
        }
        if (SSD) ssd_stage(F, layer, h, chunk); else gla_stage(F, layer, h, chunk, cf);
        la_compute_p<SSD>(lds, w, lane);
        __syncthreads();
        f32x4 o1[L::NT_O], o2[L::NT_O];
        la_compute_out<SSD>(lds, o1, o2, w, lane);
        la_state_update<SSD>(lds, S, w, lane);
        if (SSD) {
            const float Dh = F.in[I_SD][layer * 8 + h]; float ss[4] = {0.f, 0.f, 0.f, 0.f};
#pragma unroll
            for (int x = 0; x < L::NT_O; ++x) { const int p = 16 * ((w & 1) * L::NT_O + x) + c;
#pragma unroll
                for (int r = 0; r < 4; ++r) { const int i = 16 * mt + 4 * q + r; const float y = o1[x][r] + tab[192 + i] * o2[x][r] + Dh * ld_bf16(lds + L::O_VV, L::PV, i, p);
                    bf16_t* zp = proj + (size_t)(row0 + i) * DINP + PC_CZ + 64 * h + p; const float yg = y * silu_f(bf2f(*zp)); if (!dry) *zp = (bf16_t)f2bf(yg); ss[r] += yg * yg; } }
#pragma unroll
            for (int r = 0; r < 4; ++r) { float s = ss[r]; s += __shfl_xor(s, 1); s += __shfl_xor(s, 2); s += __shfl_xor(s, 4); s += __shfl_xor(s, 8);
                if (c == 0 && !dry) wsf(F, WS_PSS)[(size_t)(row0 + 16 * mt + 4 * q + r) * 16 + 2 * h + (w & 1)] = s; }
            __syncthreads();
        } else {
            float ss[4] = {0.f, 0.f, 0.f, 0.f};
#pragma unroll
            for (int x = 0; x < L::NT_O; ++x) { o1[x] += o2[x];
#pragma unroll
                for (int r = 0; r < 4; ++r) ss[r] += o1[x][r] * o1[x][r]; }
#pragma unroll
            for (int r = 0; r < 4; ++r) { float s = ss[r]; s += __shfl_xor(s, 1); s += __shfl_xor(s, 2); s += __shfl_xor(s, 4); s += __shfl_xor(s, 8);
                if (c == 0) tab[1600 + (16 * mt + 4 * q + r) * 2 + (w & 1)] = s; }
            __syncthreads();
#pragma unroll
            for (int r = 0; r < 4; ++r) { const int i = 16 * mt + 4 * q + r; const float rstd = rsqrtf((tab[1600 + 2 * i] + tab[1600 + 2 * i + 1]) * (1.f / 128.f) + EPS);
#pragma unroll
                for (int x = 0; x < L::NT_O; ++x) { const int e = 16 * ((w & 1) * L::NT_O + x) + c; bf16_t* gp = proj + (size_t)(row0 + i) * DINP + PC_BG + 128 * h + e;
                    const float y = o1[x][r] * rstd * F.in[I_GNORM][layer * 512 + 128 * h + e] * silu_f(bf2f(*gp)); if (!dry) *gp = (bf16_t)f2bf(y); } }
        }
        if (chunk_last(chunk) && !dry) { const int seq = chunk_seq(chunk);
            if (SSD) { float* so = st_out(F, O_PS, O_SS, layer, seq, 8 * 64 * 128) + (size_t)h * 64 * 128;
#pragma unroll
                for (int x = 0; x < 4; ++x) { int smt, snt; la_mt_nt<SSD>(4 * w + x, smt, snt); *(f32x4*)(so + (size_t)(16 * snt + c) * 128 + 16 * smt + 4 * q) = S[x]; } }
            else { float* so = st_out(F, O_PG, O_SG, layer, seq, 4 * 64 * 128) + (size_t)h * 64 * 128;
#pragma unroll
                for (int x = 0; x < 4; ++x) { int smt, snt; la_mt_nt<SSD>(4 * w + x, smt, snt);
#pragma unroll
                    for (int r = 0; r < 4; ++r) so[(size_t)(16 * smt + 4 * q + r) * 128 + 16 * snt + c] = S[x][r]; } }
        } else if (cc + 1 < nc && !chunk_last(chunk)) la_write_sb<SSD>(lds, S, w, lane);
        __syncthreads();
    }
}

template <bool PASS_C> DI void lru_chunk(const Ctx& F0, int layer, int chunk, bool dry = false) {
    Ctx F = F0; OPAQUE_CTX(F);
    const int h = F.wave, lane = F.lane, q = lane >> 4, c = lane & 15, row0 = 64 * chunk; const bool first = chunk_first(chunk);
    LAS unsigned char* T = F.lds + h * 9216; constexpr int TP = 144;
    bf16_t* proj = wsb(F, WS_R);
    {
        const int cc = lane & 7, rg = lane >> 3, ch = 64 * h + 8 * cc; float xr[11][8];
#pragma unroll
        for (int i = 0; i < 11; ++i) { const int tt = 8 * rg - 3 + i;
            if (tt >= 0 || !first) { const u32x4 v = *(const u32x4*)(proj + (size_t)(row0 + tt) * DINP + PC_AX + ch); unpack8(v, xr[i]); }
            else if (chunk >= 256) { const float* sp = F.in[I_SLC] + ((size_t)(layer * 8 + (chunk - 256)) * 3 + (tt + 3)) * 512 + ch; const f32x4 a = *(const f32x4*)sp, b = *(const f32x4*)(sp + 4);
                xr[i][0] = a.x; xr[i][1] = a.y; xr[i][2] = a.z; xr[i][3] = a.w; xr[i][4] = b.x; xr[i][5] = b.y; xr[i][6] = b.z; xr[i][7] = b.w; }
            else {
#pragma unroll
                for (int e = 0; e < 8; ++e) xr[i][e] = 0.f; }
        }
        const float* cwp = F.in[I_LCW] + (size_t)layer * 4 * 512 + ch; const float* cbp = F.in[I_LCB] + layer * 512 + ch;
        float wv[4][8], bv[8];
#pragma unroll
        for (int j = 0; j < 4; ++j) { const f32x4 a = *(const f32x4*)(cwp + j * 512), b = *(const f32x4*)(cwp + j * 512 + 4); wv[j][0] = a.x; wv[j][1] = a.y; wv[j][2] = a.z; wv[j][3] = a.w; wv[j][4] = b.x; wv[j][5] = b.y; wv[j][6] = b.z; wv[j][7] = b.w; }
        { const f32x4 a = *(const f32x4*)cbp, b = *(const f32x4*)(cbp + 4); bv[0] = a.x; bv[1] = a.y; bv[2] = a.z; bv[3] = a.w; bv[4] = b.x; bv[5] = b.y; bv[6] = b.z; bv[7] = b.w; }
#pragma unroll
        for (int r = 0; r < 8; ++r) { float o[8];
#pragma unroll
            for (int e = 0; e < 8; ++e) { float v = bv[e];
#pragma unroll
                for (int j = 0; j < 4; ++j) v += wv[j][e] * xr[r + j][e];
                o[e] = v; }
            *(LAS u32x4*)(T + (8 * rg + r) * TP + cc * 16) = pack8(o); }
    }
    LDS_WAIT();
    bf16x8 af[4][2];
#pragma unroll
    for (int mt = 0; mt < 4; ++mt)
#pragma unroll
        for (int ks = 0; ks < 2; ++ks) af[mt][ks] = frag_row(T, TP, 16 * mt, 32 * ks, lane);
    const bf16_t* wr_t = wsb(F, WS_LRUW) + (size_t)((layer * 2 + 0) * 8 + h) * 4096; const bf16_t* wi_t = wsb(F, WS_LRUW) + (size_t)((layer * 2 + 1) * 8 + h) * 4096;
#pragma unroll 1
    for (int nt = 0; nt < 4; ++nt) {
        bf16x8 br[2], bi[2];
#pragma unroll
        for (int ks = 0; ks < 2; ++ks) { const int o = (16 * nt + c) * 64 + 32 * ks + 8 * q; br[ks] = *(const bf16x8*)(wr_t + o); bi[ks] = *(const bf16x8*)(wi_t + o); }
        f32x4 ar[4], ai[4];
#pragma unroll
        for (int mt = 0; mt < 4; ++mt) { ar[mt] = (f32x4){0.f, 0.f, 0.f, 0.f}; ai[mt] = ar[mt];
#pragma unroll
            for (int ks = 0; ks < 2; ++ks) { ar[mt] = MFMA16(af[mt][ks], br[ks], ar[mt]); ai[mt] = MFMA16(af[mt][ks], bi[ks], ai[mt]); } }
        const int col = 64 * h + 16 * nt + c;
        const float b_r = F.in[I_LBR][layer * 512 + col], b_i = F.in[I_LBI][layer * 512 + col], c8 = -8.f * softplus_f(-F.in[I_LAM][layer * 512 + col]);
        float hc = 0.f, pc = 1.f;
        if (PASS_C) hc = chunk >= 256 ? F.in[I_SLH][(size_t)(layer * 8 + (chunk - 256)) * 512 + col] : wsf(F, WS_LRUS)[(size_t)(2 * NCH + chunk) * 512 + col];
#pragma unroll
        for (int mt = 0; mt < 4; ++mt) {
            float a[4], uu[4];
#pragma unroll
            for (int r = 0; r < 4; ++r) { const int t = 16 * mt + 4 * q + r; const float rg_ = sigm(ar[mt][r] + b_r), ig = sigm(ai[mt][r] + b_i), la = c8 * rg_;
                a[r] = __expf(la); uu[r] = sqrtf(fmaxf(-expm1f(2.f * la), 0.f)) * ig * ld_bf16(T, TP, t, 16 * nt + c); }
            const float P = (a[0] * a[1]) * (a[2] * a[3]); const float Hl = ((uu[0] * a[1] + uu[1]) * a[2] + uu[2]) * a[3] + uu[3];
            float hrun = hc, my_in = 0.f;
#pragma unroll
            for (int qq = 0; qq < 4; ++qq) { const float Pq = __shfl(P, c + 16 * qq), Hq = __shfl(Hl, c + 16 * qq); if (qq == q) my_in = hrun; hrun = Pq * hrun + Hq; pc *= Pq; }
            hc = hrun;
            if (PASS_C) { float hh = my_in;
#pragma unroll
                for (int r = 0; r < 4; ++r) { hh = a[r] * hh + uu[r]; st_bf16(T, TP, 16 * mt + 4 * q + r, 16 * nt + c, hh); } }
        }
        if (!PASS_C) { if (q == 0) { wsf(F, WS_LRUS)[(size_t)chunk * 512 + col] = pc; wsf(F, WS_LRUS)[(size_t)(NCH + chunk) * 512 + col] = hc; } }
        else if (chunk_last(chunk) && q == 0 && !dry) st_out(F, O_PLH, O_SLH, layer, chunk_seq(chunk), 512)[col] = hc;
    }
    if (PASS_C) {
        LDS_WAIT();
        const int cc = lane & 7, rg = lane >> 3;
#pragma unroll
        for (int i = 0; i < 8; ++i) { const int t = rg + 8 * i; u32x4* gp = (u32x4*)(proj + (size_t)(row0 + t) * DINP + PC_AG + 64 * h + 8 * cc);
            float hv[8], gv[8]; unpack8(*(const LAS u32x4*)(T + t * TP + cc * 16), hv); unpack8(*gp, gv);
#pragma unroll
            for (int e = 0; e < 8; ++e) hv[e] *= gelu_t(gv[e]);
            if (!dry) *gp = pack8(hv); }
        if (chunk_last(chunk) && !dry) { float* so = st_out(F, O_PLC, O_SLC, layer, chunk_seq(chunk), 3 * 512);
#pragma unroll
            for (int i = 0; i < 3; ++i) so[i * 512 + 64 * h + lane] = bf2f(proj[(size_t)(row0 + 61 + i) * DINP + PC_AX + 64 * h + lane]); }
    }
    LDS_WAIT();
}

DI void phase_mixer_a(const Ctx& F, int layer) {
    for (int it = blockIdx.x; it < 1034; it += F.G) {
        if (it < 256) la_pass_a<false>(F, layer, it >> 2, it & 3);
        else if (it < 768) la_pass_a<true>(F, layer, (it - 256) >> 3, (it - 256) & 7);
        else if (it < 1024) lru_chunk<false>(F, layer, it - 768);
        else { const int seq = it - 1024, lastrow = seq < 2 ? 8192 * (seq + 1) - 1 : MP + 64 * (seq - 1) - 1;
            float* so = st_out(F, O_PSC, O_SSC, layer, seq, 3 * 1024); const bf16_t* proj = wsb(F, WS_R);
            for (int e = F.tid; e < 3 * 1024; e += 512) so[e] = bf2f(proj[(size_t)(lastrow - 2 + (e >> 10)) * DINP + PC_XBC + (e & 1023)]); }
        __syncthreads();
    }
}
DI void phase_mixer_b(const Ctx& F, int layer, bool dry) {
    float* ds = wsf(F, WS_DS); const float* dec = wsf(F, WS_DEC);
    for (int e = blockIdx.x * 512 + F.tid; e < 2 * 12 * 8192; e += F.G * 512) {
        const int idx = e & 8191, hh = (e >> 13) % 12, b = e / (12 * 8192);
        const int ln = idx & 63, r = (idx >> 6) & 3, Tt = idx >> 8; const int a = 16 * (Tt >> 3) + 4 * (ln >> 4) + r;
        float v[32];
#pragma unroll
        for (int p = 0; p < 32; ++p) v[p] = ds[((size_t)(32 * b + p) * 12 + hh) * 8192 + idx];
        float S = 0.f;
#pragma unroll
        for (int p = 0; p < 32; ++p) { const int panel = 32 * b + p; const float dc = hh < 4 ? dec[(panel * 4 + hh) * 64 + a] : dec[64 * 4 * 64 + panel * 8 + (hh - 4)];
            if (!dry) ds[((size_t)panel * 12 + hh) * 8192 + idx] = S; S = dc * S + v[p]; }
    }
    {
        const int gw = blockIdx.x * NWAVES + F.wave; float* ls = wsf(F, WS_LRUS);
        if (gw < 1024) { const int b = gw >> 9, ch = gw & 511, l = F.lane; const int c0 = 128 * b + 2 * l;
            const float A0 = ls[(size_t)c0 * 512 + ch], H0 = ls[(size_t)(NCH + c0) * 512 + ch], A1 = ls[(size_t)(c0 + 1) * 512 + ch], H1 = ls[(size_t)(NCH + c0 + 1) * 512 + ch];
            float A = A1 * A0, H = A1 * H0 + H1;
#pragma unroll
            for (int o = 1; o < 64; o <<= 1) { const float Ap = __shfl_up(A, o), Hp = __shfl_up(H, o); if (l >= o) { H = A * Hp + H; A = A * Ap; } }
            float E = __shfl_up(H, 1); if (l == 0) E = 0.f;
            ls[(size_t)(2 * NCH + c0) * 512 + ch] = E; ls[(size_t)(2 * NCH + c0 + 1) * 512 + ch] = A0 * E + H0; }
    }
}
#ifndef MIX_MASK
#define MIX_MASK 7
#endif
DI void phase_mixer_c(const Ctx& F, int layer, bool dry) {
    for (int it = blockIdx.x; it < 1128; it += F.G) {
        if (it < 512) { if (MIX_MASK & 1) la_pass_c<true>(F, layer, 4 * (it >> 3), 4, it & 7, dry); }
        else if (it < 768) { if (MIX_MASK & 2) la_pass_c<false>(F, layer, 4 * ((it - 512) >> 2), 4, (it - 512) & 3, dry); }
        else if (it < 1032) { if (MIX_MASK & 4) lru_chunk<true>(F, layer, it - 768, dry); }
        else if (it < 1096) { if (MIX_MASK & 1) la_pass_c<true>(F, layer, 256 + ((it - 1032) >> 3), 1, (it - 1032) & 7, dry); }
        else { if (MIX_MASK & 2) la_pass_c<false>(F, layer, 256 + ((it - 1096) >> 2), 1, (it - 1096) & 3, dry); }
        __syncthreads();
    }
}
DI void phase_ssd_norm(const Ctx& F, int layer, bool dry) {
    const int gw = F.vcu * NWAVES + F.wave, NGW = F.G * NWAVES; bf16_t* proj = wsb(F, WS_R); const float* pss = wsf(F, WS_PSS);
    float gn[8]; { const float* gp = F.in[I_SNORM] + layer * 512 + 8 * F.lane; const f32x4 a = *(const f32x4*)gp, b = *(const f32x4*)(gp + 4); gn[0] = a.x; gn[1] = a.y; gn[2] = a.z; gn[3] = a.w; gn[4] = b.x; gn[5] = b.y; gn[6] = b.z; gn[7] = b.w; }
    for (int m = gw; m < M; m += NGW) {
        const f32x4* p = (const f32x4*)(pss + (size_t)m * 16); const f32x4 a = p[0], b = p[1], c = p[2], d = p[3];
        const float s = ((a.x + a.y) + (a.z + a.w)) + ((b.x + b.y) + (b.z + b.w)) + ((c.x + c.y) + (c.z + c.w)) + ((d.x + d.y) + (d.z + d.w));
        const float rstd = rsqrtf(s * (1.f / 512.f) + EPS);
        u32x4* yp = (u32x4*)(proj + (size_t)m * DINP + PC_CZ + 8 * F.lane); float v[8]; unpack8(*yp, v);
#pragma unroll
        for (int e = 0; e < 8; ++e) v[e] *= rstd * gn[e];
        *yp = pack8(v);
    }
}
DI void phase_final(const Ctx& F) {
    const int gw = F.vcu * NWAVES + F.wave, NGW = F.G * NWAVES; const float* rss = wsf(F, WS_RSSN) + (size_t)XB_PAD * 16; const float* gf = F.in[I_NFIN];
    for (int m = gw; m < M; m += NGW) { const float rs = row_rstd(rss, m); f32x4* x4 = (f32x4*)(F.out + (size_t)m * D) + F.lane;
#pragma unroll
        for (int j = 0; j < 4; ++j) { const f32x4 g = *((const f32x4*)gf + F.lane + 64 * j); x4[64 * j] = x4[64 * j] * rs * g; } }
}

constexpr int PH_PER_LAYER = 9, N_PHASES = 1 + DEPTH * PH_PER_LAYER + 1;
__global__ void __launch_bounds__(NWAVES * 64, 2) mk_fwd(Args args) {
    extern __shared__ __attribute__((aligned(16))) unsigned char lds_raw[];
    Ctx F; F.lds = (LAS unsigned char*)lds_raw; F.in = args.in; F.out = args.out; F.ws = args.ws;
    F.wave = __builtin_amdgcn_readfirstlane((int)threadIdx.x >> 6); F.lane = 0; F.tid = 0;
#define T0() (F.wave == 0 && lane_id() == 0)
    F.G = gridDim.x; { const int bx = blockIdx.x; F.vcu = (F.G % 8 == 0) ? (bx % 8) * (F.G / 8) + bx / 8 : bx; }
    volatile LAS unsigned* MISC = (volatile LAS unsigned*)(F.lds + MISC_OFF);
    if (F.wave == 0) MISC[lane_id()] = 0u;
    __syncthreads();
    XcdBarrier bar; bar.bar = (unsigned*)(args.ws + WS_CTL); bar.x = 0; bar.st = nullptr;
    if (args.use_bar) bar = xcd_barrier_post((unsigned*)(args.ws + WS_CTL), MISC + 8, T0());
    const int lo = args.ph_lo, hi = args.ph_hi;
#ifndef PH_MASK
#define PH_MASK 0xFFFFu
#endif
#define IN(k) (lo <= (k) && (k) < hi)
#define ON(b) ((PH_MASK >> (b)) & 1u)
#define SEAM(k) do { if (IN(k) && IN((k) + 1)) xcd_barrier(bar, T0()); } while (0)
#ifndef REP_MASK
#define REP_MASK 0
#endif
#define REPS(b) ((REP_MASK >> (b)) & 1)
#define XBAR() do { if (args.use_bar) xcd_barrier(bar, T0()); } while (0)
#define GP float* X = C.out; bf16_t* XB = wsb(C, WS_XB) + (size_t)XB_PAD * D; float* RSS = wsf(C, WS_RSS) + (size_t)XB_PAD * 16; bf16_t* XBN = wsb(C, WS_XBN); float* RSSN = wsf(C, WS_RSSN) + (size_t)XB_PAD * 16; \
    (void)X; (void)XB; (void)RSS; (void)XBN; (void)RSSN
#define PHC Ctx C = F; C.lane = lane_id(); C.tid = C.wave * 64 + C.lane; OPAQUE_CTX(C); { size_t zz_ = 0; asm volatile("" : "+s"(zz_)); C.ws = F.ws + zz_; C.out = (float*)((char*)F.out + zz_); }
    for (int rr_ = 0; rr_ <= REPS(0); ++rr_) { if (IN(0) && ON(0)) { PHC; convert_set(C, 0, 1 | 2 | 4 | 8 | 16 | 32 | 64 | 128, C.vcu, C.G); p0_rows(C); } if (rr_ < REPS(0)) XBAR(); }
    SEAM(0);
    for (int layer = 0; layer < DEPTH; ++layer) {
        const int pb = 1 + layer * PH_PER_LAYER;
        for (int rr_ = 0; rr_ <= REPS(1); ++rr_) { if (rr_) XBAR();
        if (IN(pb + 0) && ON(1)) { PHC; GP;
            pg8::Gemm g{XBN, wsb(C, WS_WIN), D, D, D}; pg8::StaticOrder S; S.init(M / 256, DINP / 256, C.G, (int)blockIdx.x, 0);
            EpiProj E{wsb(C, WS_R), RSSN}; pg8::gemm_phase<EpiProj, pg8::StaticOrder>(C.lds, g, S, E, C.wave);
        } }
        SEAM(pb + 0);
        for (int rr_ = 0; rr_ <= REPS(2); ++rr_) { if (rr_) XBAR(); if (IN(pb + 1) && ON(2)) { PHC; phase_mixer_a(C, layer); } }
        SEAM(pb + 1);
        for (int rr_ = 0; rr_ <= REPS(3); ++rr_) { if (rr_) XBAR();
        if (IN(pb + 2) && ON(3)) { PHC; phase_mixer_b(C, layer, rr_ < REPS(3));
            if (layer >= 1) convert_set(C, layer, 2, C.vcu, C.G); } }
        SEAM(pb + 2);
        for (int rr_ = 0; rr_ <= REPS(4); ++rr_) { if (rr_) XBAR(); if (IN(pb + 3) && ON(4)) { PHC; phase_mixer_c(C, layer, rr_ < REPS(4)); } }
        SEAM(pb + 3);
        for (int rr_ = 0; rr_ <= REPS(5); ++rr_) { if (rr_) XBAR(); if (IN(pb + 4) && ON(5)) { PHC; phase_ssd_norm(C, layer, rr_ < REPS(5)); } }
        SEAM(pb + 4);
        for (int rr_ = 0; rr_ <= REPS(6); ++rr_) { if (rr_) XBAR(); const bool dry_ = rr_ < REPS(6);
        if (IN(pb + 5) && ON(6)) { PHC; GP;
            pg8::Gemm g{wsb(C, WS_R) + PC_Y, wsb(C, WS_WOUT), DINP, DMIX, DMIX}; pg8::StaticOrder S; S.init(M / 256, D / 256, C.G, (int)blockIdx.x, 0);
            EpiRes E{layer == 0 ? C.in[I_XP] : X, layer == 0 ? C.in[I_XS] : X + (size_t)MP * D, X, XB, RSS, dry_};
            pg8::gemm_phase<EpiRes, pg8::StaticOrder>(C.lds, g, S, E, C.wave);
            if (!dry_ && C.G > 8 && (int)blockIdx.x >= 8) { __syncthreads();
                if (layer + 1 < DEPTH) convert_set(C, layer + 1, 1, (int)blockIdx.x - 8, C.G - 8);
                if (layer >= 1) convert_set(C, layer, 4 | 8 | 16 | 32 | 64, (int)blockIdx.x - 8, C.G - 8); }
        } }
        SEAM(pb + 5);
        for (int rr_ = 0; rr_ <= REPS(7); ++rr_) { if (rr_) XBAR();
        if (IN(pb + 6) && ON(7)) { PHC; GP;
            pg8::Gemm g{XB, wsb(C, WS_WGU), D, D, D}; pg8::StaticOrder S; S.init(67, 2 * DFF / 256, C.G, (int)blockIdx.x, 1);
            EpiFfn E{wsb(C, WS_R), RSS, C.in[I_FCW] + (size_t)layer * 3 * DFF, C.in[I_FCB] + layer * DFF, C.in[I_SFC] + (size_t)layer * 8 * 2 * DFF,
                     C.out + O_PFC + (size_t)layer * 2 * 2 * DFF, C.out + O_SFC + (size_t)layer * 8 * 2 * DFF};
            pg8::gemm_phase<EpiFfn, pg8::StaticOrder>(C.lds, g, S, E, C.wave);
        } }
        SEAM(pb + 6);
        for (int rr_ = 0; rr_ <= REPS(8); ++rr_) { if (rr_) XBAR(); const bool dry_ = rr_ < REPS(8);
        if (IN(pb + 7) && ON(8)) { PHC; GP;
            pg8::Gemm g{wsb(C, WS_R), wsb(C, WS_WD), DFF, DFF, DFF}; pg8::StaticOrder S; S.init(M / 256, D / 256, C.G, (int)blockIdx.x, 0);
            EpiRes E{X, X + (size_t)MP * D, X, XB, RSS, dry_}; pg8::gemm_phase<EpiRes, pg8::StaticOrder>(C.lds, g, S, E, C.wave);
            if (!dry_ && (C.G <= 8 || (int)blockIdx.x >= 8)) { const int sh = C.G > 8 ? 8 : 0;
                pg8::Gemm g2{wsb(C, WS_PB), wsb(C, WS_WPP), DPLE, DPLE, DPLE}; pg8::StaticOrder S2; S2.init(M / 256, D / 256, C.G - sh, (int)blockIdx.x - sh, 0);
                EpiPP E2{wsb(C, WS_PPO)}; pg8::gemm_phase<EpiPP, pg8::StaticOrder>(C.lds, g2, S2, E2, C.wave); }
        } }
        SEAM(pb + 7);
        for (int rr_ = 0; rr_ <= REPS(9); ++rr_) { if (rr_) XBAR(); const bool dry_ = rr_ < REPS(9);
        if (IN(pb + 8) && ON(9)) {
            { PHC; GP; pg8::Gemm g{XB, wsb(C, WS_WPG), D, D, D}; pg8::StaticOrder S; S.init(M / 256, D / 256, C.G, (int)blockIdx.x, 0);
              EpiPle E{X, X, XBN, RSS, RSSN, wsb(C, WS_PPO), dry_}; pg8::gemm_phase<EpiPle, pg8::StaticOrder>(C.lds, g, S, E, C.wave); }
        } }
        SEAM(pb + 8);
    }
    if (IN(N_PHASES - 1) && ON(10)) { PHC; phase_final(C); }
#undef IN
#undef ON
#undef SEAM
}

extern "C" void kernel_launch(void* const* d_in, const int* in_sizes, int n_in, void* d_out, int out_size, void* d_ws, size_t ws_size, hipStream_t stream) {
    static int grid = 0;
    if (grid == 0) {
        if (n_in != N_IN || (size_t)out_size != O_END || ws_size < WS_END) { fprintf(stderr, "kernel_launch: unexpected shapes: n_in %d out %d ws %zu (need %d, %zu, %zu)\n", n_in, out_size, ws_size, (int)N_IN, (size_t)O_END, (size_t)WS_END); grid = -1; return; }
        int dev = 0, cus = 0, per_cu = 0;
        if (hipGetDevice(&dev) != hipSuccess || hipDeviceGetAttribute(&cus, hipDeviceAttributeMultiprocessorCount, dev) != hipSuccess) { grid = -1; return; }
        if (hipFuncSetAttribute((const void*)mk_fwd, hipFuncAttributeMaxDynamicSharedMemorySize, LDS_BYTES) != hipSuccess) { fprintf(stderr, "kernel_launch: hipFuncSetAttribute failed\n"); grid = -1; return; }
        if (hipOccupancyMaxActiveBlocksPerMultiprocessor(&per_cu, (const void*)mk_fwd, NWAVES * 64, LDS_BYTES) != hipSuccess || per_cu < 1) { fprintf(stderr, "kernel_launch: occupancy query says %d\n", per_cu); per_cu = 1; }
        (void)hipGetLastError();
        grid = cus;
    }
    if (grid < 0) return;
    (void)hipMemsetAsync((char*)d_ws + WS_CTL, 0, CTL_ZERO_BYTES, stream);
    Args a{};
    for (int i = 0; i < N_IN; ++i) a.in[i] = (const float*)d_in[i];
    a.out = (float*)d_out; a.ws = (unsigned char*)d_ws;
#if MK_PER_PHASE
    for (int p = 0; p < N_PHASES; ++p) { a.ph_lo = p; a.ph_hi = p + 1; a.use_bar = 0; hipLaunchKernelGGL(mk_fwd, dim3(grid), dim3(NWAVES * 64), LDS_BYTES, stream, a); }
#else
    a.ph_lo = 0; a.ph_hi = N_PHASES; a.use_bar = 1;
    void* kargs[] = {&a};
    hipError_t e = hipLaunchCooperativeKernel((const void*)mk_fwd, dim3(grid), dim3(NWAVES * 64), kargs, LDS_BYTES, stream);
    if (e != hipSuccess) fprintf(stderr, "kernel_launch: cooperative launch failed: %s\n", hipGetErrorString(e));
#endif
}
```

Baseline: 2.658 ms.

## Restructure GLA/SSD chunk passes: panel-wide pass A, prefetch next chunk, coalesced gated epilogue

```diff
diff --git a/kernel.hip b/kernel.hip
--- a/kernel.hip
+++ b/kernel.hip
@@ -529,12 +529,14 @@
 DI void st_bf16(LAS unsigned char* img, int pitch, int row, int col, float v) { *(LAS bf16_t*)(img + row * pitch + col * 2) = (bf16_t)f2bf(v); }
 DI float ld_bf16(const LAS unsigned char* img, int pitch, int row, int col) { return bf2f(*(const LAS bf16_t*)(img + row * pitch + col * 2)); }
 
+#define WG_BAR() do { asm volatile("s_waitcnt lgkmcnt(0)" ::: "memory"); __builtin_amdgcn_s_barrier(); asm volatile("" ::: "memory"); } while (0)
 template <bool SSD> struct LAT {
     static constexpr int DA = SSD ? 128 : 64, DB = SSD ? 64 : 128;
-    static constexpr int PA = (DA + 8) * 2, PV = (DB + 8) * 2, PPI = 144, PS = (DB + 8) * 2;
-    static constexpr int O_QD = 0, O_KI = O_QD + 64 * PA, O_KE = O_KI + 64 * PA, O_VV = O_KE + 64 * PA, O_P = O_VV + 64 * PV, O_SB = O_P + 64 * PPI, O_TAB = O_SB + DA * PS;
+    static constexpr int PA = (DA + 8) * 2, PV = (DB + 8) * 2, PPI = 144, PS = (DB + 8) * 2, POT = (DB + 4) * 4;
+    static constexpr int O_QD = 0, O_KI = O_QD + 64 * PA, O_VV = O_KI + 64 * PA, O_VW = O_VV + 64 * PV, O_P = O_VW + (SSD ? 64 * PV : 0), O_SB = O_P + 64 * PPI, O_OT = O_SB + DA * PS, O_TAB = O_OT + 64 * POT;
     static constexpr int NT_O = DB / 32;
 };
+static_assert(LAT<true>::O_TAB + 8192 <= RING_BYTES && LAT<false>::O_TAB + 8192 <= RING_BYTES, "mixer LDS");
 template <bool SSD> DI void la_mt_nt(int T, int& mt, int& nt) { if (SSD) { mt = T >> 2; nt = T & 3; } else { mt = T >> 3; nt = T & 7; } }
 
 template <bool SSD> DI void la_state_update(LAS unsigned char* lds, f32x4 (&S)[4], int w, int lane) {
@@ -542,11 +544,11 @@
 #pragma unroll
     for (int x = 0; x < 4; ++x) { int mt, nt; la_mt_nt<SSD>(4 * w + x, mt, nt);
         if (SSD) { const float d = tab[256]; S[x] *= d; }
-        else {
+#pragma unroll
+        for (int ks = 0; ks < 2; ++ks) { const bf16x8 a = frag_tr(lds + L::O_KI, L::PA, 32 * ks, 16 * mt, lane); const bf16x8 b = frag_tr(lds + (SSD ? L::O_VW : L::O_VV), L::PV, 32 * ks, 16 * nt, lane); S[x] = MFMA16(a, b, S[x]); }
+        if (!SSD) {
 #pragma unroll
             for (int r = 0; r < 4; ++r) S[x][r] *= tab[1536 + 16 * mt + 4 * q + r]; }
-#pragma unroll
-        for (int ks = 0; ks < 2; ++ks) { const bf16x8 a = frag_tr(lds + L::O_KE, L::PA, 32 * ks, 16 * mt, lane); const bf16x8 b = frag_tr(lds + L::O_VV, L::PV, 32 * ks, 16 * nt, lane); S[x] = MFMA16(a, b, S[x]); }
     }
 }
 template <bool SSD> DI void la_write_sb(LAS unsigned char* lds, const f32x4 (&S)[4], int w, int lane) {
@@ -593,19 +595,25 @@
 }
 
 struct GlaCoef { float wlr[16]; float blr; };
-DI float gla_stage(const Ctx& F, int layer, int h, int chunk, const GlaCoef& cf) {
-    typedef LAT<false> L; LAS unsigned char* lds = F.lds; LAS float* tab = (LAS float*)(lds + L::O_TAB);
+struct GlaRaw { unsigned short qk[8][2]; u32x4 v[2]; u32x4 lr; u32x4 g[2]; };
+DI void gla_load(const Ctx& F, int h, int chunk, GlaRaw& R) {
     const bf16_t* proj = wsb(F, WS_R); const int row0 = 64 * chunk, d = F.lane, w = F.wave;
-    if (F.tid < 128) { const int t = F.tid >> 1, half = F.tid & 1; const u32x4 v = *(const u32x4*)(proj + (size_t)(row0 + t) * DINP + PC_BLR + 8 * half); float f[8]; unpack8(v, f);
+#pragma unroll
+    for (int i = 0; i < 8; ++i) { const size_t ro = (size_t)(row0 + 8 * w + i) * DINP; R.qk[i][0] = proj[ro + PC_BQ + 64 * h + d]; R.qk[i][1] = proj[ro + PC_BK + 64 * h + d]; }
+#pragma unroll
+    for (int i = 0; i < 2; ++i) { const int idx = F.tid + 512 * i, t = idx >> 4, c16 = idx & 15;
+        R.v[i] = *(const u32x4*)(proj + (size_t)(row0 + t) * DINP + PC_BV + 128 * h + 8 * c16);
+        R.g[i] = *(const u32x4*)(proj + (size_t)(row0 + t) * DINP + PC_BG + 128 * h + 8 * c16); }
+    R.lr = *(const u32x4*)(proj + (size_t)(row0 + ((F.tid >> 1) & 63)) * DINP + PC_BLR + 8 * (F.tid & 1));
+}
+DI void gla_stage(const Ctx& F, const GlaCoef& cf, const GlaRaw& R) {
+    typedef LAT<false> L; LAS unsigned char* lds = F.lds; LAS float* tab = (LAS float*)(lds + L::O_TAB); const int d = F.lane, w = F.wave;
+    if (F.tid < 128) { const int t = F.tid >> 1, half = F.tid & 1; float f[8]; unpack8(R.lr, f);
 #pragma unroll
         for (int i = 0; i < 8; ++i) tab[t * 16 + 8 * half + i] = f[i]; }
 #pragma unroll
-    for (int i = 0; i < 2; ++i) { const int idx = F.tid + 512 * i, t = idx >> 4, c16 = idx & 15;
-        *(LAS u32x4*)(lds + L::O_VV + t * L::PV + c16 * 16) = *(const u32x4*)(proj + (size_t)(row0 + t) * DINP + PC_BV + 128 * h + 8 * c16); }
-    float qv[8], kv[8];
-#pragma unroll
-    for (int i = 0; i < 8; ++i) { const size_t ro = (size_t)(row0 + 8 * w + i) * DINP; qv[i] = bf2f(proj[ro + PC_BQ + 64 * h + d]); kv[i] = bf2f(proj[ro + PC_BK + 64 * h + d]); }
-    __syncthreads();
+    for (int i = 0; i < 2; ++i) { const int idx = F.tid + 512 * i, t = idx >> 4, c16 = idx & 15; *(LAS u32x4*)(lds + L::O_VV + t * L::PV + c16 * 16) = R.v[i]; }
+    WG_BAR();
     float pre[8]; float run = 0.f;
 #pragma unroll
     for (int i = 0; i < 8; ++i) { const int t = 8 * w + i; float z = cf.blr;
@@ -613,101 +621,183 @@
         for (int r = 0; r < 16; ++r) z += tab[t * 16 + r] * cf.wlr[r];
         run += logsig_f(z) * (1.f / 16.f); pre[i] = run; }
     tab[1024 + w * 64 + d] = run;
-    __syncthreads();
+    WG_BAR();
     float off = 0.f, last = 0.f;
 #pragma unroll
     for (int ww = 0; ww < 8; ++ww) { const float tv = tab[1024 + ww * 64 + d]; last += tv; if (ww < w) off += tv; }
 #pragma unroll
     for (int i = 0; i < 8; ++i) { const int t = 8 * w + i; const float cum = off + pre[i];
-        st_bf16(lds + L::O_QD, L::PA, t, d, qv[i] * 0.125f * __expf(cum)); st_bf16(lds + L::O_KI, L::PA, t, d, kv[i] * __expf(-cum)); st_bf16(lds + L::O_KE, L::PA, t, d, kv[i] * __expf(last - cum)); }
+        st_bf16(lds + L::O_QD, L::PA, t, d, bf2f(R.qk[i][0]) * 0.125f * __expf(cum)); st_bf16(lds + L::O_KI, L::PA, t, d, bf2f(R.qk[i][1]) * __expf(-cum)); }
     if (w == 0) tab[1536 + d] = __expf(last);
-    __syncthreads();
-    return last;
-}
-DI float ssd_stage(const Ctx& F, int layer, int h, int chunk) {
+    WG_BAR();
+}
+struct SsdRaw { u32x4 x[11]; u32x4 z; unsigned short dtr; };
+DI void ssd_task(const Ctx& F, int h, int& cidx, int& rg, int& ch) {
+    cidx = F.tid % 40; rg = F.tid / 40; const int g = h >> 2;
+    ch = cidx < 8 ? 64 * h + 8 * cidx : (cidx < 24 ? 512 + 128 * g + 8 * (cidx - 8) : 768 + 128 * g + 8 * (cidx - 24));
+    asm volatile("" : "+v"(ch));
+}
+DI void ssd_load(const Ctx& F, int layer, int h, int chunk, SsdRaw& R) {
+    const bf16_t* proj = wsb(F, WS_R); const int row0 = 64 * chunk; const bool first = chunk_first(chunk);
+    if (F.tid < 320) { int cidx, rg, ch; ssd_task(F, h, cidx, rg, ch);
+#pragma unroll
+        for (int i = 0; i < 11; ++i) { const int tt = 8 * rg - 3 + i;
+            if (tt >= 0 || !first) R.x[i] = *(const u32x4*)(proj + (size_t)(row0 + tt) * DINP + PC_XBC + ch);
+            else if (chunk >= 256) { const float* sp = F.in[I_SSC] + ((size_t)(layer * 8 + (chunk - 256)) * 3 + (tt + 3)) * 1024 + ch; const f32x4 a = *(const f32x4*)sp, b = *(const f32x4*)(sp + 4);
+                u32x4 o; o.x = pk2(a.x, a.y); o.y = pk2(a.z, a.w); o.z = pk2(b.x, b.y); o.w = pk2(b.z, b.w); R.x[i] = o; }
+            else R.x[i] = (u32x4){0u, 0u, 0u, 0u};
+        }
+    }
+    R.z = *(const u32x4*)(proj + (size_t)(row0 + (F.tid >> 3)) * DINP + PC_CZ + 64 * h + 8 * (F.tid & 7));
+    R.dtr = proj[(size_t)(row0 + F.lane) * DINP + PC_DT + h];
+}
+DI float ssd_stage(const Ctx& F, int layer, int h, const SsdRaw& R) {
     typedef LAT<true> L; LAS unsigned char* lds = F.lds; LAS float* tab = (LAS float*)(lds + L::O_TAB);
-    const bf16_t* proj = wsb(F, WS_R); const int row0 = 64 * chunk, g = h >> 2; const bool first = chunk_first(chunk);
-    float xr[11][8]; int cidx = 0, rg = 0, ch = 0;
-    if (F.tid < 320) { cidx = F.tid % 40; rg = F.tid / 40;
-        ch = cidx < 8 ? 64 * h + 8 * cidx : (cidx < 24 ? 512 + 128 * g + 8 * (cidx - 8) : 768 + 128 * g + 8 * (cidx - 24));
-#pragma unroll
-        for (int i = 0; i < 11; ++i) { const int tt = 8 * rg - 3 + i;
-            if (tt >= 0 || !first) { const u32x4 v = *(const u32x4*)(proj + (size_t)(row0 + tt) * DINP + PC_XBC + ch); unpack8(v, xr[i]); }
-            else if (chunk >= 256) { const float* sp = F.in[I_SSC] + ((size_t)(layer * 8 + (chunk - 256)) * 3 + (tt + 3)) * 1024 + ch; const f32x4 a = *(const f32x4*)sp, b = *(const f32x4*)(sp + 4);
-                xr[i][0] = a.x; xr[i][1] = a.y; xr[i][2] = a.z; xr[i][3] = a.w; xr[i][4] = b.x; xr[i][5] = b.y; xr[i][6] = b.z; xr[i][7] = b.w; }
-            else {
-#pragma unroll
-                for (int e = 0; e < 8; ++e) xr[i][e] = 0.f; }
-        }
-    }
     float last = 0.f;
-    if (F.wave == 0) { const int t = F.lane; const float dtraw = bf2f(proj[(size_t)(row0 + t) * DINP + PC_DT + h]);
-        const float dt = softplus_f(dtraw + F.in[I_SDTB][layer * 8 + h]); float cum = -dt * __expf(F.in[I_SALOG][layer * 8 + h]);
+    if (F.wave == 0) { const int t = F.lane;
+        const float dt = softplus_f(bf2f(R.dtr) + F.in[I_SDTB][layer * 8 + h]); float cum = -dt * __expf(F.in[I_SALOG][layer * 8 + h]);
 #pragma unroll
         for (int o = 1; o < 64; o <<= 1) { const float v = __shfl_up(cum, o); if (t >= o) cum += v; }
         last = __shfl(cum, 63);
         tab[t] = dt; tab[64 + t] = cum; tab[128 + t] = __expf(last - cum) * dt; tab[192 + t] = __expf(cum); if (t == 0) tab[256] = __expf(last); }
-    __syncthreads();
-    if (F.tid < 320) {
+    WG_BAR();
+    if (F.tid < 320) { int cidx, rg, ch; ssd_task(F, h, cidx, rg, ch);
         const float* cwp = F.in[I_SCW] + (size_t)layer * 4 * 1024 + ch; const float* cbp = F.in[I_SCB] + layer * 1024 + ch;
         float wv[4][8], bv[8];
 #pragma unroll
         for (int j = 0; j < 4; ++j) { const f32x4 a = *(const f32x4*)(cwp + j * 1024), b = *(const f32x4*)(cwp + j * 1024 + 4); wv[j][0] = a.x; wv[j][1] = a.y; wv[j][2] = a.z; wv[j][3] = a.w; wv[j][4] = b.x; wv[j][5] = b.y; wv[j][6] = b.z; wv[j][7] = b.w; }
         { const f32x4 a = *(const f32x4*)cbp, b = *(const f32x4*)(cbp + 4); bv[0] = a.x; bv[1] = a.y; bv[2] = a.z; bv[3] = a.w; bv[4] = b.x; bv[5] = b.y; bv[6] = b.z; bv[7] = b.w; }
-#pragma unroll
-        for (int r = 0; r < 8; ++r) { const int t = 8 * rg + r; float o[8];
-#pragma unroll
-            for (int e = 0; e < 8; ++e) { float v = bv[e];
-#pragma unroll
-                for (int j = 0; j < 4; ++j) v += wv[j][e] * xr[r + j][e];
-                o[e] = silu_f(v); }
-            if (cidx < 8) *(LAS u32x4*)(lds + L::O_VV + t * L::PV + cidx * 16) = pack8(o);
-            else if (cidx < 24) { *(LAS u32x4*)(lds + L::O_KI + t * L::PA + (cidx - 8) * 16) = pack8(o); const float we = tab[128 + t];
+        float x0[8], x1[8], x2[8], x3[8]; unpack8(R.x[0], x0); unpack8(R.x[1], x1); unpack8(R.x[2], x2);
+#pragma unroll
+        for (int r = 0; r < 8; ++r) { const int t = 8 * rg + r; float o[8]; unpack8(R.x[r + 3], x3);
+#pragma unroll
+            for (int e = 0; e < 8; ++e) { const float v = bv[e] + wv[0][e] * x0[e] + wv[1][e] * x1[e] + wv[2][e] * x2[e] + wv[3][e] * x3[e]; o[e] = silu_f(v); x0[e] = x1[e]; x1[e] = x2[e]; x2[e] = x3[e]; }
+            if (cidx < 8) { *(LAS u32x4*)(lds + L::O_VV + t * L::PV + cidx * 16) = pack8(o); const float we = tab[128 + t];
 #pragma unroll
                 for (int e = 0; e < 8; ++e) o[e] *= we;
-                *(LAS u32x4*)(lds + L::O_KE + t * L::PA + (cidx - 8) * 16) = pack8(o); }
+                *(LAS u32x4*)(lds + L::O_VW + t * L::PV + cidx * 16) = pack8(o); }
+            else if (cidx < 24) *(LAS u32x4*)(lds + L::O_KI + t * L::PA + (cidx - 8) * 16) = pack8(o);
             else *(LAS u32x4*)(lds + L::O_QD + t * L::PA + (cidx - 24) * 16) = pack8(o);
         }
     }
-    __syncthreads();
+    WG_BAR();
     return last;
 }
 
-template <bool SSD> DI void la_pass_a(const Ctx& F0, int layer, int panel, int h) {
+DI void gla_pass_a(const Ctx& F0, int layer, int panel, int h) {
     Ctx F = F0; OPAQUE_CTX(F);
-    LAS unsigned char* lds = F.lds; const int w = F.wave, lane = F.lane;
+    LAS unsigned char* lds = F.lds; const int w = F.wave, lane = F.lane, d = lane; const bf16_t* proj = wsb(F, WS_R); const int row0 = 256 * panel;
+    constexpr int PK = 144, PVV = 272, O_KE = 0, O_V = 256 * PK, O_LR = O_V + 256 * PVV, O_TOT = O_LR + 256 * 16 * 4;
+    static_assert(O_TOT + 2048 <= RING_BYTES, "gla pass A LDS");
+    LAS float* lr = (LAS float*)(lds + O_LR); LAS float* tot = (LAS float*)(lds + O_TOT);
+    float wlr[16];
+#pragma unroll
+    for (int r = 0; r < 16; ++r) wlr[r] = F.in[I_GWLR][(size_t)(layer * 16 + r) * 256 + 64 * h + d];
+    const float blr = F.in[I_GBLR][layer * 256 + 64 * h + d];
+    { const int t = F.tid >> 1, half = F.tid & 1; const u32x4 v = *(const u32x4*)(proj + (size_t)(row0 + t) * DINP + PC_BLR + 8 * half); float f[8]; unpack8(v, f);
+#pragma unroll
+        for (int i = 0; i < 8; ++i) lr[t * 16 + 8 * half + i] = f[i]; }
+    unsigned short kr[32];
+#pragma unroll
+    for (int i = 0; i < 32; ++i) kr[i] = proj[(size_t)(row0 + 32 * w + i) * DINP + PC_BK + 64 * h + d];
+#pragma unroll
+    for (int i = 0; i < 8; ++i) { const int idx = F.tid + 512 * i, t = idx >> 4, c16 = idx & 15;
+        *(LAS u32x4*)(lds + O_V + t * PVV + c16 * 16) = *(const u32x4*)(proj + (size_t)(row0 + t) * DINP + PC_BV + 128 * h + 8 * c16); }
+    WG_BAR();
+    float pre[32]; float run = 0.f;
+#pragma unroll
+    for (int i = 0; i < 32; ++i) { const int t = 32 * w + i; float z = blr;
+#pragma unroll
+        for (int r = 0; r < 16; ++r) z += lr[t * 16 + r] * wlr[r];
+        run += logsig_f(z) * (1.f / 16.f); pre[i] = run; }
+    tot[w * 64 + d] = run;
+    WG_BAR();
+    float off = 0.f, last = 0.f;
+#pragma unroll
+    for (int ww = 0; ww < 8; ++ww) { const float tv = tot[ww * 64 + d]; last += tv; if (ww < w) off += tv; }
+#pragma unroll
+    for (int i = 0; i < 32; ++i) st_bf16(lds + O_KE, PK, 32 * w + i, d, bf2f(kr[i]) * __expf(last - (off + pre[i])));
+    WG_BAR();
     f32x4 S[4];
 #pragma unroll
     for (int x = 0; x < 4; ++x) S[x] = (f32x4){0.f, 0.f, 0.f, 0.f};
-    GlaCoef cf; if (!SSD) {
-#pragma unroll
-        for (int r = 0; r < 16; ++r) cf.wlr[r] = F.in[I_GWLR][(size_t)(layer * 16 + r) * 256 + 64 * h + lane];
-        cf.blr = F.in[I_GBLR][layer * 256 + 64 * h + lane]; }
-    float lastsum = 0.f;
-    const Ctx Fp = F;
-#pragma unroll 1
-    for (int cc = 0; cc < 4; ++cc) { const int chunk = 4 * panel + cc;
-        Ctx F = Fp; { unsigned z_ = 0; asm volatile("" : "+s"(z_)); F.lds = Fp.lds + z_; } LAS unsigned char* lds = F.lds;
-        float last; if (SSD) last = ssd_stage(F, layer, h, chunk); else last = gla_stage(F, layer, h, chunk, cf);
-        lastsum += last;
-        la_state_update<SSD>(lds, S, w, lane);
-        __syncthreads();
-    }
-    const int hh = SSD ? 4 + h : h;
-    la_store_ds(wsf(F, WS_DS) + ((size_t)panel * 12 + hh) * 8192, S, w, lane);
-    float* dec = wsf(F, WS_DEC);
-    if (w == 0) { if (SSD) { if (lane == 0) dec[64 * 4 * 64 + panel * 8 + h] = __expf(lastsum); } else dec[(panel * 4 + h) * 64 + lane] = __expf(lastsum); }
+    const int mt = w >> 1;
+#pragma unroll
+    for (int ks = 0; ks < 8; ++ks) { const bf16x8 a = frag_tr(lds + O_KE, PK, 32 * ks, 16 * mt, lane);
+#pragma unroll
+        for (int x = 0; x < 4; ++x) { const bf16x8 b = frag_tr(lds + O_V, PVV, 32 * ks, 16 * (((4 * w + x) & 7)), lane); S[x] = MFMA16(a, b, S[x]); } }
+    la_store_ds(wsf(F, WS_DS) + ((size_t)panel * 12 + h) * 8192, S, w, lane);
+    if (w == 0) wsf(F, WS_DEC)[(panel * 4 + h) * 64 + d] = __expf(last);
+    WG_BAR();
+}
+DI void ssd_pass_a(const Ctx& F0, int layer, int panel, int h) {
+    Ctx F = F0; OPAQUE_CTX(F);
+    LAS unsigned char* lds = F.lds; const int w = F.wave, lane = F.lane, g = h >> 2; const bf16_t* proj = wsb(F, WS_R); const int row0 = 256 * panel; const bool first = (panel & 31) == 0;
+    constexpr int PB_ = 272, PX = 144, O_B = 0, O_XW = 256 * PB_, O_WE = O_XW + 256 * PX;
+    static_assert(O_WE + 1024 <= RING_BYTES, "ssd pass A LDS");
+    LAS float* wend = (LAS float*)(lds + O_WE);
+    float last = 0.f;
+    if (w == 0) {
+        const float bias = F.in[I_SDTB][layer * 8 + h], A = -__expf(F.in[I_SALOG][layer * 8 + h]); float dt[4], cs[4]; float run = 0.f;
+#pragma unroll
+        for (int i = 0; i < 4; ++i) { dt[i] = softplus_f(bf2f(proj[(size_t)(row0 + 4 * lane + i) * DINP + PC_DT + h]) + bias); run += dt[i] * A; cs[i] = run; }
+        float inc = run;
+#pragma unroll
+        for (int o = 1; o < 64; o <<= 1) { const float v = __shfl_up(inc, o); if (lane >= o) inc += v; }
+        const float excl = inc - run; last = __shfl(inc, 63);
+#pragma unroll
+        for (int i = 0; i < 4; ++i) wend[4 * lane + i] = __expf(last - (excl + cs[i])) * dt[i];
+    }
+    WG_BAR();
+    for (int pass = 0; pass < 2; ++pass) { const int task = F.tid + 512 * pass;
+        if (task < 768) { const int cidx = task % 24, rg = task / 24;
+            const int ch = cidx < 8 ? 64 * h + 8 * cidx : 512 + 128 * g + 8 * (cidx - 8);
+            const float* cwp = F.in[I_SCW] + (size_t)layer * 4 * 1024 + ch; const float* cbp = F.in[I_SCB] + layer * 1024 + ch;
+            float wv[4][8], bv[8];
+#pragma unroll
+            for (int j = 0; j < 4; ++j) { const f32x4 a = *(const f32x4*)(cwp + j * 1024), b = *(const f32x4*)(cwp + j * 1024 + 4); wv[j][0] = a.x; wv[j][1] = a.y; wv[j][2] = a.z; wv[j][3] = a.w; wv[j][4] = b.x; wv[j][5] = b.y; wv[j][6] = b.z; wv[j][7] = b.w; }
+            { const f32x4 a = *(const f32x4*)cbp, b = *(const f32x4*)(cbp + 4); bv[0] = a.x; bv[1] = a.y; bv[2] = a.z; bv[3] = a.w; bv[4] = b.x; bv[5] = b.y; bv[6] = b.z; bv[7] = b.w; }
+            u32x4 xr[11];
+#pragma unroll
+            for (int i = 0; i < 11; ++i) { const int tt = 8 * rg - 3 + i;
+                if (tt >= 0 || !first) xr[i] = *(const u32x4*)(proj + (size_t)(row0 + tt) * DINP + PC_XBC + ch); else xr[i] = (u32x4){0u, 0u, 0u, 0u}; }
+            float x0[8], x1[8], x2[8], x3[8]; unpack8(xr[0], x0); unpack8(xr[1], x1); unpack8(xr[2], x2);
+#pragma unroll
+            for (int r = 0; r < 8; ++r) { const int t = 8 * rg + r; float o[8]; unpack8(xr[r + 3], x3);
+#pragma unroll
+                for (int e = 0; e < 8; ++e) { const float v = bv[e] + wv[0][e] * x0[e] + wv[1][e] * x1[e] + wv[2][e] * x2[e] + wv[3][e] * x3[e]; o[e] = silu_f(v); x0[e] = x1[e]; x1[e] = x2[e]; x2[e] = x3[e]; }
+                if (cidx < 8) { const float we = wend[t];
+#pragma unroll
+                    for (int e = 0; e < 8; ++e) o[e] *= we;
+                    *(LAS u32x4*)(lds + O_XW + t * PX + cidx * 16) = pack8(o); }
+                else *(LAS u32x4*)(lds + O_B + t * PB_ + (cidx - 8) * 16) = pack8(o);
+            }
+        }
+    }
+    WG_BAR();
+    f32x4 S[4];
+#pragma unroll
+    for (int x = 0; x < 4; ++x) S[x] = (f32x4){0.f, 0.f, 0.f, 0.f};
+#pragma unroll
+    for (int ks = 0; ks < 8; ++ks) { const bf16x8 a = frag_tr(lds + O_B, PB_, 32 * ks, 16 * w, lane);
+#pragma unroll
+        for (int x = 0; x < 4; ++x) { const bf16x8 b = frag_tr(lds + O_XW, PX, 32 * ks, 16 * x, lane); S[x] = MFMA16(a, b, S[x]); } }
+    la_store_ds(wsf(F, WS_DS) + ((size_t)panel * 12 + 4 + h) * 8192, S, w, lane);
+    if (w == 0 && lane == 0) wsf(F, WS_DEC)[64 * 4 * 64 + panel * 8 + h] = __expf(last);
+    WG_BAR();
 }
 
 template <bool SSD> DI void la_pass_c(const Ctx& F0, int layer, int c0, int nc, int h, bool dry) {
     Ctx F = F0; OPAQUE_CTX(F);
-    typedef LAT<SSD> L; LAS unsigned char* lds = F.lds; LAS float* tab = (LAS float*)(lds + L::O_TAB); const int w = F.wave, lane = F.lane, q = lane >> 4, c = lane & 15, mt = w >> 1;
+    typedef LAT<SSD> L; const int w = F.wave, lane = F.lane, q = lane >> 4, c = lane & 15, mt = w >> 1;
     bf16_t* proj = wsb(F, WS_R);
     f32x4 S[4];
-    GlaCoef cf; if (!SSD) {
+    GlaCoef cf; GlaRaw gr; SsdRaw sr;
+    if (!SSD) {
 #pragma unroll
         for (int r = 0; r < 16; ++r) cf.wlr[r] = F.in[I_GWLR][(size_t)(layer * 16 + r) * 256 + 64 * h + lane];
-        cf.blr = F.in[I_GBLR][layer * 256 + 64 * h + lane]; }
+        cf.blr = F.in[I_GBLR][layer * 256 + 64 * h + lane]; gla_load(F, h, c0, gr); }
+    else ssd_load(F, layer, h, c0, sr);
     const int hh = SSD ? 4 + h : h;
     const Ctx Fp = F;
 #pragma unroll 1
@@ -724,40 +814,51 @@
                         for (int r = 0; r < 4; ++r) S[x][r] = sp[r * 128]; } } }
             la_write_sb<SSD>(lds, S, w, lane);
         }
-        if (SSD) ssd_stage(F, layer, h, chunk); else gla_stage(F, layer, h, chunk, cf);
+        u32x4 gate0, gate1;
+        if (SSD) { ssd_stage(F, layer, h, sr); gate0 = sr.z; gate1 = gate0; if (cc + 1 < nc) ssd_load(F, layer, h, chunk + 1, sr); }
+        else { gla_stage(F, cf, gr); gate0 = gr.g[0]; gate1 = gr.g[1]; if (cc + 1 < nc) gla_load(F, h, chunk + 1, gr); }
         la_compute_p<SSD>(lds, w, lane);
-        __syncthreads();
+        WG_BAR();
         f32x4 o1[L::NT_O], o2[L::NT_O];
         la_compute_out<SSD>(lds, o1, o2, w, lane);
         la_state_update<SSD>(lds, S, w, lane);
         if (SSD) {
-            const float Dh = F.in[I_SD][layer * 8 + h]; float ss[4] = {0.f, 0.f, 0.f, 0.f};
+            const float Dh = F.in[I_SD][layer * 8 + h];
 #pragma unroll
             for (int x = 0; x < L::NT_O; ++x) { const int p = 16 * ((w & 1) * L::NT_O + x) + c;
 #pragma unroll
-                for (int r = 0; r < 4; ++r) { const int i = 16 * mt + 4 * q + r; const float y = o1[x][r] + tab[192 + i] * o2[x][r] + Dh * ld_bf16(lds + L::O_VV, L::PV, i, p);
-                    bf16_t* zp = proj + (size_t)(row0 + i) * DINP + PC_CZ + 64 * h + p; const float yg = y * silu_f(bf2f(*zp)); if (!dry) *zp = (bf16_t)f2bf(yg); ss[r] += yg * yg; } }
-#pragma unroll
-            for (int r = 0; r < 4; ++r) { float s = ss[r]; s += __shfl_xor(s, 1); s += __shfl_xor(s, 2); s += __shfl_xor(s, 4); s += __shfl_xor(s, 8);
-                if (c == 0 && !dry) wsf(F, WS_PSS)[(size_t)(row0 + 16 * mt + 4 * q + r) * 16 + 2 * h + (w & 1)] = s; }
-            __syncthreads();
+                for (int r = 0; r < 4; ++r) { const int i = 16 * mt + 4 * q + r; *(LAS float*)(lds + L::O_OT + i * L::POT + p * 4) = o1[x][r] + tab[192 + i] * o2[x][r] + Dh * ld_bf16(lds + L::O_VV, L::PV, i, p); } }
         } else {
             float ss[4] = {0.f, 0.f, 0.f, 0.f};
 #pragma unroll
-            for (int x = 0; x < L::NT_O; ++x) { o1[x] += o2[x];
-#pragma unroll
-                for (int r = 0; r < 4; ++r) ss[r] += o1[x][r] * o1[x][r]; }
+            for (int x = 0; x < L::NT_O; ++x) { const int e = 16 * ((w & 1) * L::NT_O + x) + c;
+#pragma unroll
+                for (int r = 0; r < 4; ++r) { const float o = o1[x][r] + o2[x][r]; ss[r] += o * o; *(LAS float*)(lds + L::O_OT + (16 * mt + 4 * q + r) * L::POT + e * 4) = o; } }
 #pragma unroll
             for (int r = 0; r < 4; ++r) { float s = ss[r]; s += __shfl_xor(s, 1); s += __shfl_xor(s, 2); s += __shfl_xor(s, 4); s += __shfl_xor(s, 8);
                 if (c == 0) tab[1600 + (16 * mt + 4 * q + r) * 2 + (w & 1)] = s; }
-            __syncthreads();
-#pragma unroll
-            for (int r = 0; r < 4; ++r) { const int i = 16 * mt + 4 * q + r; const float rstd = rsqrtf((tab[1600 + 2 * i] + tab[1600 + 2 * i + 1]) * (1.f / 128.f) + EPS);
-#pragma unroll
-                for (int x = 0; x < L::NT_O; ++x) { const int e = 16 * ((w & 1) * L::NT_O + x) + c; bf16_t* gp = proj + (size_t)(row0 + i) * DINP + PC_BG + 128 * h + e;
-                    const float y = o1[x][r] * rstd * F.in[I_GNORM][layer * 512 + 128 * h + e] * silu_f(bf2f(*gp)); if (!dry) *gp = (bf16_t)f2bf(y); } }
         }
-        if (chunk_last(chunk) && !dry) { const int seq = chunk_seq(chunk);
+        WG_BAR();
+        if (SSD) { const int i = F.tid >> 3, p0 = 8 * (F.tid & 7); float zv[8], yv[8]; unpack8(gate0, zv); float ss = 0.f;
+            const f32x4 ya = *(const LAS f32x4*)(lds + L::O_OT + i * L::POT + p0 * 4), yb = *(const LAS f32x4*)(lds + L::O_OT + i * L::POT + p0 * 4 + 16);
+            yv[0] = ya.x; yv[1] = ya.y; yv[2] = ya.z; yv[3] = ya.w; yv[4] = yb.x; yv[5] = yb.y; yv[6] = yb.z; yv[7] = yb.w;
+#pragma unroll
+            for (int e = 0; e < 8; ++e) { yv[e] *= silu_f(zv[e]); ss += yv[e] * yv[e]; }
+            ss += __shfl_xor(ss, 1); ss += __shfl_xor(ss, 2); ss += __shfl_xor(ss, 4);
+            if (!dry) { *(u32x4*)(proj + (size_t)(row0 + i) * DINP + PC_CZ + 64 * h + p0) = pack8(yv);
+                if ((F.tid & 7) == 0) { f32x2 pv; pv.x = ss; pv.y = 0.f; *(f32x2*)(wsf(F, WS_PSS) + (size_t)(row0 + i) * 16 + 2 * h) = pv; } }
+        } else {
+#pragma unroll
+            for (int k = 0; k < 2; ++k) { const int idx = F.tid + 512 * k, i = idx >> 4, e0 = 8 * (idx & 15); float gv[8], yv[8]; unpack8(k ? gate1 : gate0, gv);
+                const float rstd = rsqrtf((tab[1600 + 2 * i] + tab[1600 + 2 * i + 1]) * (1.f / 128.f) + EPS);
+                const f32x4 ya = *(const LAS f32x4*)(lds + L::O_OT + i * L::POT + e0 * 4), yb = *(const LAS f32x4*)(lds + L::O_OT + i * L::POT + e0 * 4 + 16);
+                const float* gn = F.in[I_GNORM] + layer * 512 + 128 * h + e0; const f32x4 na = *(const f32x4*)gn, nb = *(const f32x4*)(gn + 4);
+                yv[0] = ya.x * na.x; yv[1] = ya.y * na.y; yv[2] = ya.z * na.z; yv[3] = ya.w * na.w; yv[4] = yb.x * nb.x; yv[5] = yb.y * nb.y; yv[6] = yb.z * nb.z; yv[7] = yb.w * nb.w;
+#pragma unroll
+                for (int e = 0; e < 8; ++e) yv[e] *= rstd * silu_f(gv[e]);
+                if (!dry) *(u32x4*)(proj + (size_t)(row0 + i) * DINP + PC_BG + 128 * h + e0) = pack8(yv); }
+        }
+        if (chunk_last(chunk)) { if (!dry) { const int seq = chunk_seq(chunk);
             if (SSD) { float* so = st_out(F, O_PS, O_SS, layer, seq, 8 * 64 * 128) + (size_t)h * 64 * 128;
 #pragma unroll
                 for (int x = 0; x < 4; ++x) { int smt, snt; la_mt_nt<SSD>(4 * w + x, smt, snt); *(f32x4*)(so + (size_t)(16 * snt + c) * 128 + 16 * smt + 4 * q) = S[x]; } }
@@ -765,9 +866,9 @@
 #pragma unroll
                 for (int x = 0; x < 4; ++x) { int smt, snt; la_mt_nt<SSD>(4 * w + x, smt, snt);
 #pragma unroll
-                    for (int r = 0; r < 4; ++r) so[(size_t)(16 * smt + 4 * q + r) * 128 + 16 * snt + c] = S[x][r]; } }
-        } else if (cc + 1 < nc && !chunk_last(chunk)) la_write_sb<SSD>(lds, S, w, lane);
-        __syncthreads();
+                    for (int r = 0; r < 4; ++r) so[(size_t)(16 * smt + 4 * q + r) * 128 + 16 * snt + c] = S[x][r]; } } }
+        } else if (cc + 1 < nc) la_write_sb<SSD>(lds, S, w, lane);
+        WG_BAR();
     }
 }
 
@@ -827,7 +928,7 @@
             float a[4], uu[4];
 #pragma unroll
             for (int r = 0; r < 4; ++r) { const int t = 16 * mt + 4 * q + r; const float rg_ = sigm(ar[mt][r] + b_r), ig = sigm(ai[mt][r] + b_i), la = c8 * rg_;
-                a[r] = __expf(la); uu[r] = sqrtf(fmaxf(-expm1f(2.f * la), 0.f)) * ig * ld_bf16(T, TP, t, 16 * nt + c); }
+                a[r] = __expf(la); uu[r] = sqrtf(fmaxf(1.f - a[r] * a[r], 0.f)) * ig * ld_bf16(T, TP, t, 16 * nt + c); }
             const float P = (a[0] * a[1]) * (a[2] * a[3]); const float Hl = ((uu[0] * a[1] + uu[1]) * a[2] + uu[2]) * a[3] + uu[3];
             float hrun = hc, my_in = 0.f;
 #pragma unroll
@@ -858,8 +959,8 @@
 
 DI void phase_mixer_a(const Ctx& F, int layer) {
     for (int it = blockIdx.x; it < 1034; it += F.G) {
-        if (it < 256) la_pass_a<false>(F, layer, it >> 2, it & 3);
-        else if (it < 768) la_pass_a<true>(F, layer, (it - 256) >> 3, (it - 256) & 7);
+        if (it < 256) gla_pass_a(F, layer, it >> 2, it & 3);
+        else if (it < 768) ssd_pass_a(F, layer, (it - 256) >> 3, (it - 256) & 7);
         else if (it < 1024) lru_chunk<false>(F, layer, it - 768);
         else { const int seq = it - 1024, lastrow = seq < 2 ? 8192 * (seq + 1) - 1 : MP + 64 * (seq - 1) - 1;
             float* so = st_out(F, O_PSC, O_SSC, layer, seq, 3 * 1024); const bf16_t* proj = wsb(F, WS_R);
```

After: 2.405 ms. 9.5% less time.
